# Kernel optimization log

Hardware: AMD Instinct MI355X
Metric: run time of the kernel (lower is better)

Reference implementation:

```python
import math
import jax
import jax.numpy as jnp
from jax import lax
import numpy as np


D_MODEL = 1024
BATCH = 8
SEQ = 4096
DEPTH = 1

GRID_W = 64
CTX_LEN = 256
RET_HEADS = 4
RET_DK = D_MODEL // RET_HEADS
RET_DV = 2 * RET_DK
RET_CHUNK = 128
DIFF_DH = 64
DIFF_HEADS = D_MODEL // (2 * DIFF_DH)
DIFF_BLOCK = 128
D_FF = ((8 * D_MODEL // 3 + 127) // 128) * 128
CONV_W = 3
ROPE_BASE = 10000.0
LN_EPS = 1e-5
RET_Q = RET_HEADS * RET_DK
RET_V = RET_HEADS * RET_DV
DIFF_QK = DIFF_HEADS * 2 * DIFF_DH
DIFF_V = DIFF_HEADS * 2 * DIFF_DH
IN_SIZES = (RET_Q, RET_Q, RET_V, RET_V, DIFF_QK, DIFF_QK, DIFF_V, D_MODEL, D_MODEL)
N_IN = 2 * RET_Q + 2 * RET_V + 2 * DIFF_QK + DIFF_V + 2 * D_MODEL


def layer_norm(x, g, b):
    xf = x.astype(jnp.float32)
    mu = xf.mean(-1, keepdims=True)
    var = jnp.mean(jnp.square(xf - mu), -1, keepdims=True)
    return ((xf - mu) * lax.rsqrt(var + LN_EPS) * g + b).astype(x.dtype)


def axial_rope(row, col, head_dim):
    half = head_dim // 2
    inv = ROPE_BASE ** (-(jnp.arange(0, half, 2, dtype=jnp.float32) / half))
    ang = jnp.concatenate([row[:, None] * inv, col[:, None] * inv], axis=-1)
    return jnp.cos(ang), jnp.sin(ang)


def apply_rope(x, cos, sin):
    d = x.shape[-1] // 2
    x1, x2 = x[..., :d], x[..., d:]
    return jnp.concatenate([x1 * cos - x2 * sin, x2 * cos + x1 * sin], axis=-1)


def split_in(p):
    offs = np.cumsum(IN_SIZES)[:-1].tolist()
    return jnp.split(p, offs, axis=-1)


def to_heads(t, n):
    B, T, _ = t.shape
    return t.reshape(B, T, n, -1).transpose(0, 2, 1, 3)


def merge_heads(t):
    B, H, T, d = t.shape
    return t.transpose(0, 2, 1, 3).reshape(B, T, H * d)


def diff_qk_heads(t):
    B, T, _ = t.shape
    return t.reshape(B, T, DIFF_HEADS, 2, DIFF_DH).transpose(0, 2, 3, 1, 4)


def project_heads(p, rope_ret=None, rope_dif=None):
    qr, kr, vr, gr, qd, kd, vd, gate_r, gate_d = split_in(p)
    qr, kr, vr = to_heads(qr, RET_HEADS), to_heads(kr, RET_HEADS), to_heads(vr, RET_HEADS)
    qd, kd = diff_qk_heads(qd), diff_qk_heads(kd)
    vd = to_heads(vd, DIFF_HEADS)
    if rope_ret is not None:
        qr, kr = apply_rope(qr, *rope_ret), apply_rope(kr, *rope_ret)
        qd, kd = apply_rope(qd, *rope_dif), apply_rope(kd, *rope_dif)
    return (qr, kr * RET_DK ** -0.5, vr, gr, qd * DIFF_DH ** -0.5, kd, vd, gate_r, gate_d)


def retention_chunked(q, k, v, log_g, s0):
    B, H, T, _ = q.shape
    dv = v.shape[-1]
    n = T // RET_CHUNK
    pos = jnp.arange(RET_CHUNK, dtype=jnp.float32)
    rel = pos[:, None] - pos[None, :]
    d_in = jnp.where(rel >= 0, jnp.exp(jnp.maximum(rel, 0.0) * log_g[:, None, None]), 0.0)
    d_q = jnp.exp((pos + 1.0) * log_g[:, None])[..., None]
    d_k = jnp.exp((RET_CHUNK - 1.0 - pos) * log_g[:, None])[..., None]
    d_s = jnp.exp(RET_CHUNK * log_g)[:, None, None]

    def chunks(t):
        return t.reshape(B, H, n, RET_CHUNK, t.shape[-1]).transpose(2, 0, 1, 3, 4)

    def step(s, qkv):
        qc, kc, vc = qkv
        inner = jnp.einsum('bhqd,bhkd->bhqk', qc, kc) * d_in
        y = jnp.einsum('bhqk,bhkv->bhqv', inner, vc) + jnp.einsum('bhqd,bhdv->bhqv', qc, s) * d_q
        s = s * d_s + jnp.einsum('bhkd,bhkv->bhdv', kc * d_k, vc)
        return s, y

    s_fin, ys = lax.scan(step, s0, (chunks(q), chunks(k), chunks(v)))
    return ys.transpose(1, 2, 0, 3, 4).reshape(B, H, T, dv), s_fin


def context_state(k, v, log_g, reverse):
    P = k.shape[2]
    pos = jnp.arange(P, dtype=jnp.float32)
    dist = pos if reverse else (P - 1.0) - pos
    w = jnp.exp(dist[None, :] * log_g[:, None])
    return jnp.einsum('bhtd,bhtv->bhdv', k * w[None, :, :, None], v)


def flip_t(t):
    return t[:, :, ::-1]


def diff_attention(q, k, v, lam):
    B, H, _, T, d = q.shape
    nb = T // DIFF_BLOCK
    qb = q.reshape(B, H, 2, nb, DIFF_BLOCK, d).transpose(3, 0, 1, 2, 4, 5)

    def one(qblk):
        s = jnp.einsum('bhcqd,bhckd->bhcqk', qblk, k)
        p = jax.nn.softmax(s, axis=-1)
        a = p[:, :, 0] - lam * p[:, :, 1]
        return jnp.einsum('bhqk,bhkv->bhqv', a, v)

    o = lax.map(one, qb)
    return o.transpose(1, 2, 0, 3, 4).reshape(B, H, T, v.shape[-1])


def retention_readout(y, g, w):
    mu = y.mean(-1, keepdims=True)
    var = jnp.mean(jnp.square(y - mu), -1, keepdims=True)
    y = merge_heads((y - mu) * lax.rsqrt(var + LN_EPS))
    return (jax.nn.silu(g) * y) @ w


def diff_readout(o, g_sub, lam_init, w):
    o = o * lax.rsqrt(jnp.mean(jnp.square(o), -1, keepdims=True) + LN_EPS) * g_sub * (1.0 - lam_init)
    return merge_heads(o) @ w


def merge_branches(y_ret, y_dif, gate_r, gate_d, b_gate, w_o):
    gr = jax.nn.sigmoid(gate_r + b_gate[:D_MODEL])
    gd = jax.nn.sigmoid(gate_d + b_gate[D_MODEL:])
    return (gr * y_ret + gd * y_dif) @ w_o


def dwconv_centred(a, w, b):
    pad = CONV_W // 2
    T = a.shape[1]
    ap = jnp.pad(a, ((0, 0), (pad, pad), (0, 0)))
    out = b
    for j in range(CONV_W):
        out = out + ap[:, j:j + T] * w[j]
    return out


def conv_ffn(h, w_up, conv_w, conv_b, w_down):
    u, gate = jnp.split(h @ w_up, 2, axis=-1)
    u = dwconv_centred(u, conv_w, conv_b)
    return (jax.nn.gelu(u, approximate=False) * gate) @ w_down


def setup_inputs(seed: int = 0) -> dict:
    key = jax.random.key(seed)
    ks = jax.random.split(key, 24)
    L, D = DEPTH, D_MODEL
    beta = (8.0 * DEPTH) ** -0.25

    def nrm(k, shape, scale):
        return scale * jax.random.normal(k, shape, jnp.float32)

    gamma0 = 1.0 - 2.0 ** (-5.0 - np.arange(RET_HEADS, dtype=np.float32))
    logit0 = jnp.asarray(np.log(gamma0 / (1.0 - gamma0)), jnp.float32)
    return {
        'x': nrm(ks[0], (BATCH, SEQ, D), 1.0),
        'c': nrm(ks[1], (BATCH, D), 1.0),
        'ctx': nrm(ks[2], (BATCH, CTX_LEN, D), 1.0),
        'c_ctx': nrm(ks[3], (D,), 1.0),
        'ln_in_g': 1.0 + nrm(ks[4], (D,), 0.02),
        'ln_in_b': nrm(ks[5], (D,), 0.02),
        'w_mod': nrm(ks[6], (L, D, 6 * D), 0.5 * D ** -0.5),
        'b_mod': nrm(ks[7], (L, 6 * D), 0.02),
        'w_in': nrm(ks[8], (L, D, N_IN), D ** -0.5),
        'b_gate': nrm(ks[9], (L, 2 * D), 0.02),
        'ret_decay_logit': logit0 + nrm(ks[10], (L, 2, RET_HEADS), 0.1),
        'diff_lambda': nrm(ks[11], (L, 4, DIFF_DH), 0.1),
        'diff_subln_g': 1.0 + nrm(ks[12], (L, 2 * DIFF_DH), 0.02),
        'w_ret_out': nrm(ks[13], (L, RET_V, D), RET_V ** -0.5),
        'w_diff_out': nrm(ks[14], (L, DIFF_V, D), DIFF_V ** -0.5),
        'w_o': nrm(ks[15], (L, D, D), beta * D ** -0.5),
        'ln1_g': 1.0 + nrm(ks[16], (L, D), 0.02),
        'ln1_b': nrm(ks[17], (L, D), 0.02),
        'w_up': nrm(ks[18], (L, D, 2 * D_FF), D ** -0.5),
        'conv_w': nrm(ks[19], (L, CONV_W, D_FF), CONV_W ** -0.5),
        'conv_b': nrm(ks[20], (L, D_FF), 0.02),
        'w_down': nrm(ks[21], (L, D_FF, D), beta * D_FF ** -0.5),
        'ln2_g': 1.0 + nrm(ks[22], (L, D), 0.02),
        'ln2_b': nrm(ks[23], (L, D), 0.02),
    }


def reference(x, c, ctx, c_ctx, ln_in_g, ln_in_b, w_mod, b_mod, w_in, b_gate, ret_decay_logit,
              diff_lambda, diff_subln_g, w_ret_out, w_diff_out, w_o, ln1_g, ln1_b,
              w_up, conv_w, conv_b, w_down, ln2_g, ln2_b):
    f32 = jnp.float32
    dtype = x.dtype
    S = x.shape[1]
    ROWS = S // GRID_W
    row = jnp.repeat(jnp.arange(ROWS, dtype=f32), GRID_W)
    col = jnp.tile(jnp.arange(GRID_W, dtype=f32), ROWS)
    rope_ret = axial_rope(row, col, RET_DK)
    rope_dif = axial_rope(row, col, DIFF_DH)
    alpha = (2.0 * DEPTH) ** 0.25

    x = layer_norm(x, ln_in_g, ln_in_b)
    xc = layer_norm(ctx, ln_in_g, ln_in_b)
    cond = jax.nn.silu(c)
    cond_ctx = jax.nn.silu(c_ctx)

    for i in range(DEPTH):
        ctx_out = i < DEPTH - 1
        lam_init = 0.8 - 0.6 * math.exp(-0.3 * i)
        mod = cond @ w_mod[i] + b_mod[i]
        mod_c = cond_ctx @ w_mod[i] + b_mod[i]
        sh1, sc1, g1, sh2, sc2, g2 = jnp.split(mod[:, None, :], 6, axis=-1)
        sh1c, sc1c, g1c, sh2c, sc2c, g2c = jnp.split(mod_c, 6)

        lq1, lk1, lq2, lk2 = diff_lambda[i].astype(f32)
        lam = jnp.exp(jnp.sum(lq1 * lk1)) - jnp.exp(jnp.sum(lq2 * lk2)) + lam_init
        log_g = jax.nn.log_sigmoid(ret_decay_logit[i].astype(f32))

        p = ((x * (1 + sc1) + sh1) @ w_in[i]).astype(f32)
        pc = ((xc * (1 + sc1c) + sh1c) @ w_in[i]).astype(f32)
        qr, kr, vr, gr, qd, kd, vd, gate_r, gate_d = project_heads(p, rope_ret, rope_dif)
        qr_c, kr_c, vr_c, gr_c, qd_c, kd_c, vd_c, gate_r_c, gate_d_c = project_heads(pc)

        if ctx_out:
            zeros = jnp.zeros(kr_c.shape[:2] + (RET_DK, RET_DV), f32)
            yc_f, s_f = retention_chunked(qr_c, kr_c, vr_c, log_g[0], zeros)
            yc_b, s_b = retention_chunked(flip_t(qr_c), flip_t(kr_c), flip_t(vr_c), log_g[1], zeros)
            yc_ret = yc_f + flip_t(yc_b)
        else:
            s_f = context_state(kr_c, vr_c, log_g[0], reverse=False)
            s_b = context_state(kr_c, vr_c, log_g[1], reverse=True)
        y_f, _ = retention_chunked(qr, kr, vr, log_g[0], s_f)
        y_b, _ = retention_chunked(flip_t(qr), flip_t(kr), flip_t(vr), log_g[1], s_b)
        y_ret = retention_readout(y_f + flip_t(y_b), gr, w_ret_out[i])

        k_all = jnp.concatenate([kd, kd_c], axis=3)
        v_all = jnp.concatenate([vd, vd_c], axis=2)
        y_dif = diff_readout(diff_attention(qd, k_all, v_all, lam), diff_subln_g[i], lam_init, w_diff_out[i])

        y_mix = merge_branches(y_ret, y_dif, gate_r, gate_d, b_gate[i], w_o[i]).astype(dtype)
        x = layer_norm(alpha * x + g1 * y_mix, ln1_g[i], ln1_b[i])

        if ctx_out:
            yc_r = retention_readout(yc_ret, gr_c, w_ret_out[i])
            yc_d = diff_readout(diff_attention(qd_c, kd_c, vd_c, lam), diff_subln_g[i], lam_init, w_diff_out[i])
            yc_mix = merge_branches(yc_r, yc_d, gate_r_c, gate_d_c, b_gate[i], w_o[i]).astype(dtype)
            xc = layer_norm(alpha * xc + g1c * yc_mix, ln1_g[i], ln1_b[i])

        y_ff = conv_ffn(x * (1 + sc2) + sh2, w_up[i], conv_w[i], conv_b[i], w_down[i])
        x = layer_norm(alpha * x + g2 * y_ff, ln2_g[i], ln2_b[i])
        if ctx_out:
            yc_ff = conv_ffn(xc * (1 + sc2c) + sh2c, w_up[i], conv_w[i], conv_b[i], w_down[i])
            xc = layer_norm(alpha * xc + g2c * yc_ff, ln2_g[i], ln2_b[i])

    return x
```

## Files before the change

### kernel.hip

```cpp
#include <hip/hip_runtime.h>
#include <hip/hip_cooperative_groups.h>
namespace cg = cooperative_groups;
#include <cstdio>
#include <cstdint>
#include <cmath>

typedef unsigned short bf16_t;
typedef short bf16x8 __attribute__((ext_vector_type(8)));
typedef float f32x4 __attribute__((ext_vector_type(4)));

constexpr int D = 1024, NB = 8, SEQ = 4096, CTX = 256, ML = NB * SEQ  , MC = NB * CTX  , MA = ML + MC  ;
constexpr int NIN = 11264, DFF = 2816;
constexpr int C_QR = 0, C_KR = 1024, C_VR = 2048, C_GR = 4096, C_QD = 6144, C_KD = 7168, C_VD = 8192, C_GATE = 9216;
constexpr float LN_EPS = 1e-5f;
constexpr float ALPHA = 1.189207115002721f;
constexpr float LAM_INIT = 0.2f;

constexpr size_t MiB = 1u << 20;
constexpr size_t WS_MOD = 0;
constexpr size_t WS_TAB = 256 * 1024;
constexpr size_t WS_SCAL = 320 * 1024;
constexpr size_t WS_BAR = 384 * 1024;
constexpr size_t WS_STATS = 512 * 1024;
constexpr size_t WS_RS = 1 * MiB;
constexpr size_t WS_WIN = 2 * MiB;
constexpr size_t WS_WRET = 24 * MiB;
constexpr size_t WS_WDIF = 28 * MiB;
constexpr size_t WS_WO = 30 * MiB;
constexpr size_t WS_WUP = 32 * MiB;
constexpr size_t WS_WDN = 43 * MiB;
constexpr size_t WS_XM = 50 * MiB;
constexpr size_t WS_R = 118 * MiB;
constexpr size_t WS_QR = WS_R;
constexpr size_t WS_KR = WS_R + 64 * MiB;
constexpr size_t WS_VR = WS_R + 132 * MiB;
constexpr size_t WS_SST = WS_R + 272 * MiB;
constexpr size_t WS_QD = WS_R;
constexpr size_t WS_KD = WS_R + 64 * MiB;
constexpr size_t WS_VD = WS_R + 132 * MiB;
constexpr size_t WS_OD = WS_R + 200 * MiB;
constexpr size_t WS_AD = WS_R + 328 * MiB;
constexpr size_t WS_SG = WS_R;
constexpr size_t WS_MR = WS_R + 128 * MiB;
constexpr size_t WS_MB = WS_R + 256 * MiB;
constexpr size_t WS_U = WS_R;
constexpr size_t WS_H = WS_R + 176 * MiB;
constexpr size_t WS_NEED = 512 * MiB;

__device__ __forceinline__ float bf2f(bf16_t v) { return __uint_as_float(((unsigned)v) << 16); }
__device__ __forceinline__ bf16_t f2bf(float f) { unsigned u = __float_as_uint(f); return (bf16_t)((u + 0x7fffu + ((u >> 16) & 1u)) >> 16); }
__device__ __forceinline__ float siluf(float x) { return x / (1.f + __expf(-x)); }
__device__ __forceinline__ float sigmf(float x) { return 1.f / (1.f + __expf(-x)); }
__device__ __forceinline__ float wave_sum(float v) {
#pragma unroll
    for (int o = 1; o < 64; o <<= 1) v += __shfl_xor(v, o);
    return v;
}

#define LAS __attribute__((address_space(3)))
__device__ __forceinline__ unsigned pk2(float lo, float hi) { return (unsigned)f2bf(lo) | ((unsigned)f2bf(hi) << 16); }
typedef unsigned v4u __attribute__((ext_vector_type(4)));
template <int MAP>
__device__ __forceinline__ void transpose_item(const float* __restrict__ W, int K, int N, bf16_t* __restrict__ WT, float* scr, int item, int lane) {
    const int nblk = N / 32, kb = item / nblk, nb = item % nblk, k0 = 64 * kb, n0 = 32 * nb;
    int s0 = n0;
    if (MAP == 1) { if (n0 >= C_QD && n0 < C_QD + 2048) { const int r = n0 - C_QD, t = r >> 8, p = r & 255, bj = p >> 7, qq = p & 127; s0 = C_QD + t * 256 + 64 * (qq >> 5) + 32 * bj; } }
    if (MAP == 2) { const int t = n0 >> 8, p = n0 & 255; s0 = p < 128 ? 128 * t + p : 2816 + 128 * t + (p - 128); }
#pragma unroll 8
    for (int i = 0; i < 32; ++i) { const int kk = 2 * i + (lane >> 5); scr[kk * 33 + (lane & 31)] = W[(size_t)(k0 + kk) * N + s0 + (lane & 31)]; }
    __builtin_amdgcn_s_waitcnt(0xC07F); __builtin_amdgcn_wave_barrier();
    const int c = lane & 7;
#pragma unroll
    for (int j = 0; j < 4; ++j) { const int n = (lane >> 3) + 8 * j; const float* s = scr + (8 * c) * 33 + n;
        v4u o; o.x = pk2(s[0 * 33], s[1 * 33]); o.y = pk2(s[2 * 33], s[3 * 33]); o.z = pk2(s[4 * 33], s[5 * 33]); o.w = pk2(s[6 * 33], s[7 * 33]);
        *(v4u*)(WT + (size_t)(n0 + n) * K + k0 + 8 * c) = o; }
    __builtin_amdgcn_s_waitcnt(0xC07F); __builtin_amdgcn_wave_barrier();
}


struct Ctx { int tid, lane, wave, bx, G, gw, NGW, gt, NGT; unsigned char* lds; };

__device__ __forceinline__ void d_mod(const Ctx& C, const float* __restrict__ c, const float* __restrict__ cctx, const float* __restrict__ wmod,
                                      const float* __restrict__ bmod, float* __restrict__ MOD) {
    if (C.bx >= 192) return;
    float* sc = (float*)C.lds;
    float* red = sc + 9 * 1024;
    for (int i = C.tid; i < 9 * 1024; i += 512) { const int r = i >> 10, k = i & 1023; const float v = r < 8 ? c[r * 1024 + k] : cctx[k]; sc[i] = siluf(v); }
    __syncthreads();
    for (int grp = C.bx; grp < 192; grp += C.G) {
        const int col = C.tid & 31, ks = C.tid >> 5, j = grp * 32 + col;
        float acc[9];
#pragma unroll
        for (int r = 0; r < 9; ++r) acc[r] = 0.f;
        for (int k = ks * 64; k < ks * 64 + 64; ++k) { const float w = wmod[(size_t)k * 6144 + j];
#pragma unroll
            for (int r = 0; r < 9; ++r) acc[r] += sc[r * 1024 + k] * w; }
#pragma unroll
        for (int r = 0; r < 9; ++r) red[(ks * 9 + r) * 32 + col] = acc[r];
        __syncthreads();
        if (C.tid < 288) { const int r = C.tid >> 5, cc = C.tid & 31; float a = bmod[grp * 32 + cc];
#pragma unroll
            for (int s = 0; s < 16; ++s) a += red[(s * 9 + r) * 32 + cc];
            MOD[r * 6144 + grp * 32 + cc] = a; }
        __syncthreads();
    }
}

__device__ __forceinline__ void sincos_acc(float ang, float& cs, float& sn) {
    const double TWO_PI = 6.283185307179586476925286766559;
    double a = (double)ang; const double k = rint(a / TWO_PI); double r = a - k * TWO_PI;
    const double r2 = r * r;
    double s = 1.0, c = 1.0;
#pragma unroll
    for (int n = 13; n >= 1; --n) { s = 1.0 - s * r2 / (double)((2 * n) * (2 * n + 1)); c = 1.0 - c * r2 / (double)((2 * n - 1) * (2 * n)); }
    sn = (float)(r * s); cs = (float)c;
}
__device__ __forceinline__ void d_tables(const Ctx& C, const float* __restrict__ logit, const float* __restrict__ dlam, float* __restrict__ TAB, float* __restrict__ SCAL) {
    if (C.bx == C.G - 1) {
        if (C.tid < 64) { float a = dlam[C.tid] * dlam[64 + C.tid], b = dlam[128 + C.tid] * dlam[192 + C.tid];
            a = wave_sum(a); b = wave_sum(b);
            if (C.tid == 0) SCAL[0] = expf(a) - expf(b) + LAM_INIT;
        } else if (C.tid < 72) { const float x = logit[C.tid - 64]; SCAL[1 + C.tid - 64] = fminf(x, 0.f) - log1pf(expf(-fabsf(x))); }
    }
    for (int i = C.gt; i < 64 * 64 + 64 * 16; i += C.NGT) {
        if (i < 4096) { const int p = i >> 6, f = i & 63; const float inv = powf(10000.f, -((float)(2 * f) / 128.f)); float cs, sn; sincos_acc((float)p * inv, cs, sn); TAB[i] = cs; TAB[4096 + i] = sn; }
        else { const int q = i - 4096, p = q >> 4, f = q & 15; const float inv = powf(10000.f, -((float)(2 * f) / 32.f)); float cs, sn; sincos_acc((float)p * inv, cs, sn); TAB[8192 + q] = cs; TAB[8192 + 1024 + q] = sn; }
    }
}

__device__ __forceinline__ void d_lnmod(const Ctx& C, const float* __restrict__ x, const float* __restrict__ ctx, const float* __restrict__ g, const float* __restrict__ bb,
                                        const float* __restrict__ MOD, bf16_t* __restrict__ XM, float* __restrict__ STATS) {
    const int lane = C.lane;
    for (int row = C.gw; row < MA; row += C.NGW) {
        const float* src = row < ML ? x + (size_t)row * D : ctx + (size_t)(row - ML) * D;
        const int mr = row < ML ? row / SEQ : 8;
        const float* sh = MOD + mr * 6144; const float* sc = sh + 1024;
        f32x4 v[4]; float s = 0.f;
#pragma unroll
        for (int j = 0; j < 4; ++j) { v[j] = *(const f32x4*)(src + j * 256 + lane * 4); s += (v[j].x + v[j].y) + (v[j].z + v[j].w); }
        const float mean = wave_sum(s) * (1.f / D); float s2 = 0.f;
#pragma unroll
        for (int j = 0; j < 4; ++j) { v[j] = v[j] - mean; s2 += (v[j].x * v[j].x + v[j].y * v[j].y) + (v[j].z * v[j].z + v[j].w * v[j].w); }
        const float rstd = 1.f / sqrtf(wave_sum(s2) * (1.f / D) + LN_EPS);
        if (row < ML && lane == 0) { STATS[row * 2] = mean; STATS[row * 2 + 1] = rstd; }
#pragma unroll
        for (int j = 0; j < 4; ++j) { const int c0 = j * 256 + lane * 4;
            const f32x4 gg = *(const f32x4*)(g + c0), bv = *(const f32x4*)(bb + c0), s1 = *(const f32x4*)(sc + c0), h1 = *(const f32x4*)(sh + c0);
            const f32x4 xn = v[j] * rstd * gg + bv; const f32x4 o = xn * (s1 + 1.f) + h1;
            ushort4 w; w.x = f2bf(o.x); w.y = f2bf(o.y); w.z = f2bf(o.z); w.w = f2bf(o.w);
            *(ushort4*)(XM + (size_t)row * D + c0) = w; }
    }
}

template <class Epi>
__device__ __forceinline__ void d_gemm(const Ctx& C, const bf16_t* __restrict__ A, int lda, const bf16_t* __restrict__ Bt, int ldb, int M, int N, int K, const Epi& epi) {
    const int fr = C.lane & 15, fq = C.lane >> 4, ntn = N / 256, nt = (M / 128) * ntn;
    for (int t = C.bx; t < nt; t += C.G) {
        const int row0 = (t / ntn) * 128 + (C.wave >> 2) * 64, col0 = (t % ntn) * 256 + (C.wave & 3) * 64;
        f32x4 acc[4][4];
#pragma unroll
        for (int i = 0; i < 4; ++i)
#pragma unroll
            for (int j = 0; j < 4; ++j) acc[i][j] = (f32x4){0.f, 0.f, 0.f, 0.f};
        const bf16_t* Ap = A + (size_t)(row0 + fr) * lda + fq * 8;
        const bf16_t* Bp = Bt + (size_t)(col0 + fr) * ldb + fq * 8;
        for (int k0 = 0; k0 < K; k0 += 32) {
            bf16x8 a[4], b[4];
#pragma unroll
            for (int i = 0; i < 4; ++i) { a[i] = *(const bf16x8*)(Ap + (size_t)i * 16 * lda + k0); b[i] = *(const bf16x8*)(Bp + (size_t)i * 16 * ldb + k0); }
#pragma unroll
            for (int i = 0; i < 4; ++i)
#pragma unroll
                for (int j = 0; j < 4; ++j) acc[i][j] = __builtin_amdgcn_mfma_f32_16x16x32_bf16(a[i], b[j], acc[i][j], 0, 0, 0);
        }
#pragma unroll
        for (int i = 0; i < 4; ++i)
#pragma unroll
            for (int j = 0; j < 4; ++j)
#pragma unroll
                for (int r = 0; r < 4; ++r) epi(row0 + i * 16 + fq * 4 + r, col0 + j * 16 + fr, acc[i][j][r]);
    }
}

struct EpiRetQKV { bf16_t *QR, *KR, *VR;
    __device__ __forceinline__ void operator()(int r, int c, float v) const {
        if (c < 1024) { if (r < ML) QR[(size_t)r * 1024 + c] = f2bf(v); }
        else if (c < 2048) KR[(size_t)r * 1024 + (c - 1024)] = f2bf(v * 0.0625f);
        else VR[(size_t)r * 2048 + (c - 2048)] = f2bf(v); } };
struct EpiDifQKV { bf16_t *QD, *KD, *VD;
    __device__ __forceinline__ void operator()(int r, int c, float v) const {
        if (c < 1024) { if (r < ML) QD[(size_t)r * 1024 + c] = f2bf(v * 0.125f); }
        else if (c < 2048) KD[(size_t)r * 1024 + (c - 1024)] = f2bf(v);
        else VD[(size_t)r * 1024 + (c - 2048)] = f2bf(v); } };
struct EpiGr { bf16_t* YR; const float* RS;
    __device__ __forceinline__ void operator()(int r, int c, float v) const {
        const int h = c >> 9; const float mu = RS[(r * 4 + h) * 2], rs = RS[(r * 4 + h) * 2 + 1];
        const size_t o = (size_t)r * 2048 + c; const float yn = (bf2f(YR[o]) - mu) * rs; YR[o] = f2bf(siluf(v) * yn); } };
struct EpiGate { bf16_t* SG; const float* bg;
    __device__ __forceinline__ void operator()(int r, int c, float v) const { SG[(size_t)r * 2048 + c] = f2bf(sigmf(v + bg[c])); } };
struct EpiMr { float* MR; const bf16_t* SG;
    __device__ __forceinline__ void operator()(int r, int c, float v) const { MR[(size_t)r * 1024 + c] = bf2f(SG[(size_t)r * 2048 + c]) * v; } };
struct EpiMb { bf16_t* MB; const float* MR; const bf16_t* SG;
    __device__ __forceinline__ void operator()(int r, int c, float v) const { MB[(size_t)r * 1024 + c] = f2bf(MR[(size_t)r * 1024 + c] + bf2f(SG[(size_t)r * 2048 + 1024 + c]) * v); } };
struct EpiZ1 { float* Z; const float* x; const float* STATS; const float* g; const float* b; const float* MOD;
    __device__ __forceinline__ void operator()(int r, int c, float v) const {
        const float xn = (x[(size_t)r * 1024 + c] - STATS[r * 2]) * STATS[r * 2 + 1] * g[c] + b[c];
        Z[(size_t)r * 1024 + c] = ALPHA * xn + MOD[(r / SEQ) * 6144 + 2048 + c] * v; } };
struct EpiUG { bf16_t* UG;
    __device__ __forceinline__ void operator()(int r, int c, float v) const { UG[(size_t)r * 5632 + c] = f2bf(v); } };
struct EpiZ2 { float* Z; const float* MOD;
    __device__ __forceinline__ void operator()(int r, int c, float v) const { const size_t o = (size_t)r * 1024 + c; Z[o] = ALPHA * Z[o] + MOD[(r / SEQ) * 6144 + 5120 + c] * v; } };

__device__ __forceinline__ void d_rope_ret(const Ctx& C, bf16_t* __restrict__ X, const float* __restrict__ TAB) {
    for (int idx = C.gt; idx < ML * 512; idx += C.NGT) {
        const int row = idx >> 9, p = idx & 511, h = p >> 7, j = p & 127;
        const int t = row & (SEQ - 1), pr = t >> 6, pc = t & 63;
        const int ti = j < 64 ? pr * 64 + j : pc * 64 + (j - 64);
        const float cs = TAB[ti], sn = TAB[4096 + ti];
        bf16_t* a = X + (size_t)row * 1024 + h * 256 + j;
        const float x1 = bf2f(a[0]), x2 = bf2f(a[128]);
        a[0] = f2bf(x1 * cs - x2 * sn); a[128] = f2bf(x2 * cs + x1 * sn);
    }
}
__device__ __forceinline__ void d_rope_dif(const Ctx& C, bf16_t* __restrict__ X, const float* __restrict__ TAB) {
    for (int idx = C.gt; idx < ML * 512; idx += C.NGT) {
        const int row = idx >> 9, p = idx & 511, blk = p >> 5, j = p & 31;
        const int t = row & (SEQ - 1), pr = t >> 6, pc = t & 63;
        const int ti = j < 16 ? pr * 16 + j : pc * 16 + (j - 16);
        const float cs = TAB[8192 + ti], sn = TAB[8192 + 1024 + ti];
        bf16_t* a = X + (size_t)row * 1024 + blk * 64 + j;
        const float x1 = bf2f(a[0]), x2 = bf2f(a[32]);
        a[0] = f2bf(x1 * cs - x2 * sn); a[32] = f2bf(x2 * cs + x1 * sn);
    }
}

__device__ __forceinline__ void d_ret_naive(const Ctx& C, const bf16_t* __restrict__ QR, const bf16_t* __restrict__ KR, const bf16_t* __restrict__ VR,
                                            bf16_t* __restrict__ YR, float* __restrict__ Sg, const float* __restrict__ SCAL) {
    bf16_t* qs = (bf16_t*)C.lds; bf16_t* ks = qs + 128 * 256; bf16_t* vs = ks + 128 * 256; bf16_t* Ps = qs;
    const int tid = C.tid;
    for (int bid = C.bx; bid < 256; bid += C.G) {
    const int vsl = bid & 7, h = (bid >> 3) & 3, b = bid >> 5;
    float* S = Sg + (size_t)bid * 16384;
    const float lgf = SCAL[1 + h], lgb = SCAL[5 + h];
    const int c = tid & 63, g8 = tid >> 6;
    for (int pass = 0; pass < 2; ++pass) {
        const float lg = pass ? lgb : lgf;
        for (int i = 0; i < 32; ++i) S[(g8 * 32 + i) * 64 + c] = 0.f;
        __syncthreads();
        for (int step = 0; step < 34; ++step) {
            const bool lat = step >= 2;
            int tz = 0; asm volatile("" : "+v"(tz));
            int rowbase;
            if (!lat) { const int cc = pass ? 1 - step : step; rowbase = ML + b * CTX + cc * 128; }
            else { const int n = pass ? 33 - step : step - 2; rowbase = b * SEQ + n * 128; }
            for (int p = tid; p < 128 * 32; p += 512) { const int r = p >> 5, ch = p & 31;
                *(bf16x8*)(ks + r * 256 + ch * 8) = *(const bf16x8*)(KR + (size_t)(rowbase + r) * 1024 + h * 256 + ch * 8);
                if (lat) *(bf16x8*)(qs + r * 256 + ch * 8) = *(const bf16x8*)(QR + (size_t)(rowbase + r) * 1024 + h * 256 + ch * 8); }
            for (int p = tid; p < 128 * 8; p += 512) { const int r = p >> 3, ch = p & 7;
                *(bf16x8*)(vs + r * 64 + ch * 8) = *(const bf16x8*)(VR + (size_t)(rowbase + r) * 2048 + h * 512 + vsl * 64 + ch * 8); }
            __syncthreads();
            if (lat) {
                float yacc[16];
#pragma unroll
                for (int ii = 0; ii < 16; ++ii) { const int i = g8 * 16 + ii + tz; float a = 0.f;
#pragma unroll 2
                    for (int d = 0; d < 256; ++d) a += bf2f(qs[i * 256 + d]) * bf2f(f2bf(S[d * 64 + c]));
                    yacc[ii] = a * __expf(lg * (pass ? (float)(128 - i) : (float)(i + 1))); }
                if (pass == 0) {
                    const int j = (tid & 127) + tz, g4 = tid >> 7; float pv[32];
#pragma unroll
                    for (int ii = 0; ii < 32; ++ii) { const int i = g4 * 32 + ii; float a = 0.f;
#pragma unroll 2
                        for (int d = 0; d < 256; ++d) a += bf2f(qs[i * 256 + d]) * bf2f(ks[j * 256 + d]);
                        const float m = i > j ? __expf(lgf * (float)(i - j)) : (i < j ? __expf(lgb * (float)(j - i)) : 2.f);
                        pv[ii] = a * m; }
                    __syncthreads();
#pragma unroll
                    for (int ii = 0; ii < 32; ++ii) Ps[(g4 * 32 + ii) * 128 + j] = f2bf(pv[ii]);
                    __syncthreads();
#pragma unroll
                    for (int ii = 0; ii < 16; ++ii) { const int i = g8 * 16 + ii; float a = 0.f;
#pragma unroll 2
                        for (int jj = 0; jj < 128; ++jj) a += bf2f(Ps[i * 128 + jj]) * bf2f(vs[jj * 64 + c]);
                        yacc[ii] += a; }
                }
#pragma unroll
                for (int ii = 0; ii < 16; ++ii) { const int i = g8 * 16 + ii; bf16_t* yp = YR + (size_t)(rowbase + i) * 2048 + h * 512 + vsl * 64 + c;
                    if (pass == 0) *yp = f2bf(yacc[ii]); else *yp = f2bf(bf2f(*yp) + yacc[ii]); }
            }
            const float ds = __expf(lg * 128.f);
            float acc[32];
#pragma unroll
            for (int i = 0; i < 32; ++i) acc[i] = 0.f;
#pragma unroll 1
            for (int jj = 0; jj < 128; ++jj) { const float vv = bf2f(f2bf(bf2f(vs[jj * 64 + c]) * __expf(lg * (pass ? (float)(jj + tz) : (float)(127 - jj + tz)))));
#pragma unroll
                for (int i = 0; i < 32; ++i) acc[i] += bf2f(ks[jj * 256 + g8 * 32 + i]) * vv; }
            __syncthreads();
#pragma unroll
            for (int i = 0; i < 32; ++i) { float* sp = S + (g8 * 32 + i) * 64 + c; *sp = *sp * ds + acc[i]; }
            __syncthreads();
        }
    }
    }
}

constexpr int ATTN_NAIVE_LDS = 64 * 64 * 2 + 64 * 128 * 2 + 64 * 65 * 4;
__device__ __forceinline__ void d_attn_naive(const Ctx& C, const bf16_t* __restrict__ QD, const bf16_t* __restrict__ KD, const bf16_t* __restrict__ VD, bf16_t* __restrict__ OD) {
    const int half = C.tid >> 8, tid = C.tid & 255, qi = tid >> 2, part = tid & 3;
    unsigned char* base = C.lds + half * ATTN_NAIVE_LDS;
    bf16_t* Ks = (bf16_t*)base; bf16_t* Vs = Ks + 64 * 64; float* Pm = (float*)(Vs + 64 * 128);
    for (int vb2 = C.bx; vb2 < 4096; vb2 += C.G) {
        const int vb = vb2 * 2 + half;
        const int qb = vb & 63, cc = (vb >> 6) & 1, h = (vb >> 7) & 7, b = vb >> 10;
        const int qrow = b * SEQ + qb * 64 + qi;
        float q[64];
#pragma unroll
        for (int d = 0; d < 64; ++d) q[d] = bf2f(QD[(size_t)qrow * 1024 + h * 128 + cc * 64 + d]);
        float o[32];
#pragma unroll
        for (int e = 0; e < 32; ++e) o[e] = 0.f;
        float m = -1e30f, l = 0.f;
        for (int kt = 0; kt < 68; ++kt) {
            const int krow0 = kt < 64 ? b * SEQ + kt * 64 : ML + b * CTX + (kt - 64) * 64;
            for (int p = tid; p < 64 * 8; p += 256) { const int r = p >> 3, ch = p & 7; *(bf16x8*)(Ks + r * 64 + ch * 8) = *(const bf16x8*)(KD + (size_t)(krow0 + r) * 1024 + h * 128 + cc * 64 + ch * 8); }
            for (int p = tid; p < 64 * 16; p += 256) { const int r = p >> 4, ch = p & 15; *(bf16x8*)(Vs + r * 128 + ch * 8) = *(const bf16x8*)(VD + (size_t)(krow0 + r) * 1024 + h * 128 + ch * 8); }
            __syncthreads();
            float s[16]; float mx = -1e30f;
#pragma unroll
            for (int jj = 0; jj < 16; ++jj) { const int j = part * 16 + jj; float a = 0.f;
#pragma unroll
                for (int d = 0; d < 64; ++d) a += q[d] * bf2f(Ks[j * 64 + d]);
                s[jj] = a; mx = fmaxf(mx, a); }
            mx = fmaxf(mx, __shfl_xor(mx, 1)); mx = fmaxf(mx, __shfl_xor(mx, 2));
            const float mn = fmaxf(m, mx), al = __expf(m - mn); m = mn;
            float ps = 0.f;
#pragma unroll
            for (int jj = 0; jj < 16; ++jj) { const float p = __expf(s[jj] - mn); ps += p; Pm[qi * 65 + part * 16 + jj] = bf2f(f2bf(p)); }
            l = l * al + ps;
#pragma unroll
            for (int e = 0; e < 32; ++e) o[e] *= al;
            __syncthreads();
            for (int j = 0; j < 64; ++j) { const float p = Pm[qi * 65 + j];
#pragma unroll
                for (int e = 0; e < 32; ++e) o[e] += p * bf2f(Vs[j * 128 + part * 32 + e]); }
            __syncthreads();
        }
        l += __shfl_xor(l, 1); l += __shfl_xor(l, 2);
        const float il = 1.f / l;
#pragma unroll
        for (int e = 0; e < 32; ++e) OD[(size_t)qrow * 2048 + h * 256 + cc * 128 + part * 32 + e] = f2bf(o[e] * il);
    }
}

__device__ __forceinline__ void d_prep_diff(const Ctx& C, const bf16_t* __restrict__ OD, const float* __restrict__ gsub, const float* __restrict__ SCAL, bf16_t* __restrict__ AD) {
    const int t = C.tid & 255, h = t >> 5, l = t & 31; const float lam = SCAL[0];
    for (int r2 = C.bx; r2 < ML / 2; r2 += C.G) {
        const int row = r2 * 2 + (C.tid >> 8);
        float a[4]; float ss = 0.f;
#pragma unroll
        for (int i = 0; i < 4; ++i) { const int e = l * 4 + i; a[i] = bf2f(OD[(size_t)row * 2048 + h * 256 + e]) - lam * bf2f(OD[(size_t)row * 2048 + h * 256 + 128 + e]); ss += a[i] * a[i]; }
#pragma unroll
        for (int o = 1; o < 32; o <<= 1) ss += __shfl_xor(ss, o);
        const float rs = 1.f / sqrtf(ss * (1.f / 128.f) + LN_EPS);
#pragma unroll
        for (int i = 0; i < 4; ++i) { const int e = l * 4 + i; AD[(size_t)row * 1024 + h * 128 + e] = f2bf(a[i] * rs * gsub[e] * (1.f - LAM_INIT)); }
    }
}
__device__ __forceinline__ void d_ret_stats(const Ctx& C, const bf16_t* __restrict__ YR, float* __restrict__ RS) {
    for (int it = C.gw; it < ML * 4; it += C.NGW) {
        const int row = it >> 2, h = it & 3;
        float v[8]; float s = 0.f;
#pragma unroll
        for (int i = 0; i < 8; ++i) { v[i] = bf2f(YR[(size_t)row * 2048 + h * 512 + C.lane * 8 + i]); s += v[i]; }
        const float mu = wave_sum(s) * (1.f / 512.f); float s2 = 0.f;
#pragma unroll
        for (int i = 0; i < 8; ++i) { const float d = v[i] - mu; s2 += d * d; }
        const float var = wave_sum(s2) * (1.f / 512.f);
        if (C.lane == 0) { RS[it * 2] = mu; RS[it * 2 + 1] = 1.f / sqrtf(var + LN_EPS); }
    }
}

__device__ __forceinline__ void d_ln_rows(const Ctx& C, float* __restrict__ Z, const float* __restrict__ g, const float* __restrict__ bb, const float* __restrict__ MOD, bf16_t* __restrict__ XM) {
    const int lane = C.lane;
    for (int row = C.gw; row < ML; row += C.NGW) {
        float* src = Z + (size_t)row * D;
        f32x4 v[4]; float s = 0.f;
#pragma unroll
        for (int j = 0; j < 4; ++j) { v[j] = *(const f32x4*)(src + j * 256 + lane * 4); s += (v[j].x + v[j].y) + (v[j].z + v[j].w); }
        const float mean = wave_sum(s) * (1.f / D); float s2 = 0.f;
#pragma unroll
        for (int j = 0; j < 4; ++j) { v[j] = v[j] - mean; s2 += (v[j].x * v[j].x + v[j].y * v[j].y) + (v[j].z * v[j].z + v[j].w * v[j].w); }
        const float rstd = 1.f / sqrtf(wave_sum(s2) * (1.f / D) + LN_EPS);
        const float* sh = MOD + (row / SEQ) * 6144 + 3072; const float* sc = sh + 1024;
#pragma unroll
        for (int j = 0; j < 4; ++j) { const int c0 = j * 256 + lane * 4;
            const f32x4 gg = *(const f32x4*)(g + c0), bv = *(const f32x4*)(bb + c0);
            const f32x4 xn = v[j] * rstd * gg + bv; *(f32x4*)(src + c0) = xn;
            if (XM) { const f32x4 s1 = *(const f32x4*)(sc + c0), h1 = *(const f32x4*)(sh + c0); const f32x4 o = xn * (s1 + 1.f) + h1;
                ushort4 w; w.x = f2bf(o.x); w.y = f2bf(o.y); w.z = f2bf(o.z); w.w = f2bf(o.w); *(ushort4*)(XM + (size_t)row * D + c0) = w; } }
    }
}

__device__ __forceinline__ void d_convgate(const Ctx& C, const bf16_t* __restrict__ UG, int row_off, const float* __restrict__ cw, const float* __restrict__ cb, bf16_t* __restrict__ H) {
    for (int idx = C.gt; idx < (ML / 2) * DFF; idx += C.NGT) {
        const int lr = idx / DFF, f = idx % DFF, row = row_off + lr, t = row & (SEQ - 1);
        const int uc = (f >> 7) * 256 + (f & 127);
        float u = cb[f] + cw[DFF + f] * bf2f(UG[(size_t)lr * 5632 + uc]);
        if (t > 0) u += cw[f] * bf2f(UG[(size_t)(lr - 1) * 5632 + uc]);
        if (t < SEQ - 1) u += cw[2 * DFF + f] * bf2f(UG[(size_t)(lr + 1) * 5632 + uc]);
        const float ge = 0.5f * u * (1.f + erff(u * 0.70710678118654752f));
        H[(size_t)row * DFF + f] = f2bf(ge * bf2f(UG[(size_t)lr * 5632 + uc + 128]));
    }
}

namespace pg8 {
#define PG8_LAS __attribute__((address_space(3)))
typedef unsigned short bf16_t;
typedef short bf16x8 __attribute__((ext_vector_type(8)));
typedef float f32x4 __attribute__((ext_vector_type(4)));
typedef unsigned u32x4 __attribute__((ext_vector_type(4)));
constexpr int BM = 256, BK = 64, HALF = 128, HTB = HALF * BK * 2  , STAGE_BYTES = 8 * HTB, NXCD = 8, WGM = 8;

__host__ __device__ __forceinline__ int lds_byte(int r, int c) { const int st = (r >> 4) * 2 + (c >> 5), rr = r & 15, cc = c & 31, ob = rr * 64 + cc * 2; return st * 1024 + (ob ^ (((ob >> 9) & 1) << 5)); }
__host__ __device__ __forceinline__ void stage_rc(int b, int& R, int& C) { const int st = b / 1024, sb = b % 1024, swz = sb ^ (((sb >> 9) & 1) << 5); R = (st >> 1) * 16 + swz / 64; C = (st & 1) * 32 + (swz % 64) / 2; }
__host__ __device__ __forceinline__ int perm32(int rho) { const int n = rho >> 4, i = rho & 15; return 8 * (i >> 2) + 4 * n + (i & 3); }

struct Unit { int pm, pn; };
struct Gemm { const bf16_t* A; const bf16_t* Bt; int M, N, K; };

struct StaticOrder {
    int nM, nN, nwg, G, c;
    __host__ __device__ void init(int M, int N, int G_, int c_) { nM = M / BM; nN = N / BM; nwg = nM * nN; G = G_; c = c_; }
    __host__ __device__ bool next(int i, Unit& u) const {
        const long L = (long)i * G + c; if (L >= nwg) return false;
        int wgid = (int)L; { const int q = nwg / NXCD, r = nwg % NXCD, xcd = wgid % NXCD, off = wgid / NXCD; wgid = (xcd < r ? xcd * (q + 1) : r * (q + 1) + (xcd - r) * q) + off; }
        const int nig = WGM * nN, gid = wgid / nig, fm = gid * WGM, gsz = (nM - fm) < WGM ? (nM - fm) : WGM;
        u.pm = fm + ((wgid % nig) % gsz); u.pn = (wgid % nig) / gsz; return true;
    }
    __device__ __forceinline__ void a_ready(const Unit&) const {}
    __device__ __forceinline__ void done(const Unit&) const {}
};

template <class Epi, class Sched, bool ALIGN_EPI = false, bool SP2 = false>
__device__ __forceinline__ void gemm_phase(PG8_LAS unsigned char* lds, const Gemm g, const Sched& S, const Epi& E) {
    int tid_ = threadIdx.x; asm volatile("" : "+v"(tid_));
    const int tid = tid_, wid = __builtin_amdgcn_readfirstlane(tid >> 6), lane = tid & 63, wr = wid >> 2, wc = wid & 3, fr = lane & 15, fq = lane >> 4;
    const int K = g.K, nt = K / BK;
    unsigned voffA[2], voffB[2];
#pragma unroll
    for (int i = 0; i < 2; ++i) { int R, C; stage_rc(tid * 16 + i * 8192, R, C); const int Rb = Epi::PERM ? ((R & ~31) + perm32(R & 31)) : R;
        voffA[i] = (unsigned)(R * K + C) * 2u; voffB[i] = (unsigned)(Rb * K + C) * 2u; }
    const size_t kstep = (size_t)(BK * 2);
    const size_t hstep = (size_t)HALF * K * 2;
    const size_t tstep = 2 * hstep;
    const unsigned ldsw = (unsigned)wid * 1024u;
    const int aoff = lds_byte(wr * 64 + fr, fq * 8), boff = lds_byte(wc * 32 + fr, fq * 8);
#define PG8_SA(b, h) (((b) * 2 + (h)) * HTB)
#define PG8_SB(b, h) ((4 + (b) * 2 + (h)) * HTB)
#define PG8_STAGE(bufoff, gbase, voff) do { _Pragma("unroll") for (int _i = 0; _i < 2; ++_i) \
        __builtin_amdgcn_global_load_lds((const unsigned*)((const char*)(gbase) + (voff)[_i]), (PG8_LAS unsigned*)(lds + (bufoff) + ldsw + _i * 8192), 16, 0, 0); } while (0)
#define PG8_LDA(dst, b, h) do { _Pragma("unroll") for (int m = 0; m < 4; ++m) _Pragma("unroll") for (int k = 0; k < 2; ++k) dst[m][k] = *(const PG8_LAS bf16x8*)(lds + PG8_SA(b, h) + aoff + m * 2048 + k * 1024); } while (0)
#define PG8_LDB(dst, b, h) do { _Pragma("unroll") for (int n = 0; n < 2; ++n) _Pragma("unroll") for (int k = 0; k < 2; ++k) dst[n][k] = *(const PG8_LAS bf16x8*)(lds + PG8_SB(b, h) + boff + n * 2048 + k * 1024); } while (0)
#define PG8_MMA(ai, bj, At, Bt) do { __builtin_amdgcn_s_setprio(1); _Pragma("unroll") for (int m = 0; m < 4; ++m) _Pragma("unroll") for (int n = 0; n < 2; ++n) _Pragma("unroll") for (int k = 0; k < 2; ++k) \
        acc[ai][bj][m][n] = __builtin_amdgcn_mfma_f32_16x16x32_bf16(Bt[n][k], At[m][k], acc[ai][bj][m][n], 0, 0, 0); __builtin_amdgcn_s_setprio(0); } while (0)
#define PG8_WAIT_V(n) asm volatile("s_waitcnt vmcnt(" #n ")" ::: "memory")
#define PG8_WAIT_L(n) asm volatile("s_waitcnt lgkmcnt(" #n ")" ::: "memory")
#define PG8_BAR __builtin_amdgcn_s_barrier()
#define PG8_SCHED __builtin_amdgcn_sched_barrier(0)
    Unit cur, nxt; int ui = 0;
    if (!S.next(0, cur)) return;
    f32x4 acc[2][2][4][2];
#pragma unroll
    for (int a = 0; a < 2; ++a)
#pragma unroll
        for (int b = 0; b < 2; ++b)
#pragma unroll
            for (int m = 0; m < 4; ++m)
#pragma unroll
                for (int n = 0; n < 2; ++n) acc[a][b][m][n] = (f32x4){0.f, 0.f, 0.f, 0.f};
    bf16x8 At[4][2], B0[2][2], B1[2][2];
    const char* cA = (const char*)g.A + (size_t)cur.pm * tstep; const char* cB = (const char*)g.Bt + (size_t)cur.pn * tstep;
    S.a_ready(cur);
    if constexpr (SP2) {
        PG8_STAGE(PG8_SB(0, 0), cB, voffB); PG8_STAGE(PG8_SB(0, 1), cB + hstep, voffB); PG8_STAGE(PG8_SA(0, 0), cA, voffA); PG8_STAGE(PG8_SA(0, 1), cA + hstep, voffA);
        if (wr == 1) PG8_BAR;
        PG8_WAIT_V(2); PG8_BAR;
        PG8_STAGE(PG8_SB(1, 0), cB + kstep, voffB); PG8_STAGE(PG8_SA(1, 0), cA + kstep, voffA); PG8_STAGE(PG8_SB(1, 1), cB + hstep + kstep, voffB);
        PG8_WAIT_V(6); PG8_BAR;
    } else {
        PG8_STAGE(PG8_SB(0, 0), cB, voffB); PG8_STAGE(PG8_SA(0, 0), cA, voffA); PG8_STAGE(PG8_SB(0, 1), cB + hstep, voffB); PG8_STAGE(PG8_SA(0, 1), cA + hstep, voffA);
        if (wr == 1) PG8_BAR;
        PG8_WAIT_V(4); PG8_BAR;
        PG8_STAGE(PG8_SB(1, 0), cB + kstep, voffB); PG8_STAGE(PG8_SA(1, 0), cA + kstep, voffA); PG8_STAGE(PG8_SB(1, 1), cB + hstep + kstep, voffB);
        PG8_WAIT_V(6); PG8_BAR;
    }
    for (;;) {
        const bool has_next = S.next(ui + 1, nxt);
        const char* nA = has_next ? (const char*)g.A + (size_t)nxt.pm * tstep : cA; const char* nB = has_next ? (const char*)g.Bt + (size_t)nxt.pn * tstep : cB;
        for (int t = 0; t < nt; t += 2) {
            const bool last = (t == nt - 2);
            const char* a1 = cA + (size_t)(t + 1) * kstep;
            const char* a2 = last ? nA : cA + (size_t)(t + 2) * kstep; const char* b2 = last ? nB : cB + (size_t)(t + 2) * kstep;
            const char* a3 = a2 + kstep; const char* b3 = b2 + kstep;
            if (last && has_next) S.a_ready(nxt);
            if constexpr (SP2) {
            PG8_LDB(B0, 0, 0); PG8_LDB(B1, 0, 1); PG8_SCHED; PG8_LDA(At, 0, 0); PG8_STAGE(PG8_SA(1, 1), a1 + hstep, voffA);
            PG8_WAIT_V(8); PG8_WAIT_L(0); PG8_BAR; PG8_MMA(0, 0, At, B0); PG8_MMA(0, 1, At, B1); PG8_BAR; PG8_SCHED;
            PG8_LDA(At, 0, 1); PG8_STAGE(PG8_SB(0, 0), b2, voffB); PG8_STAGE(PG8_SB(0, 1), b2 + hstep, voffB); PG8_STAGE(PG8_SA(0, 0), a2, voffA);
            PG8_WAIT_V(8); PG8_WAIT_L(0); PG8_BAR; PG8_MMA(1, 0, At, B0); PG8_MMA(1, 1, At, B1); PG8_BAR; PG8_SCHED;
            PG8_LDB(B0, 1, 0); PG8_LDB(B1, 1, 1); PG8_SCHED; PG8_LDA(At, 1, 0); PG8_STAGE(PG8_SA(0, 1), a2 + hstep, voffA);
            PG8_WAIT_V(8); PG8_WAIT_L(0); PG8_BAR; PG8_MMA(0, 0, At, B0); PG8_MMA(0, 1, At, B1); PG8_BAR; PG8_SCHED;
            PG8_LDA(At, 1, 1); PG8_STAGE(PG8_SB(1, 0), b3, voffB); PG8_STAGE(PG8_SB(1, 1), b3 + hstep, voffB); PG8_STAGE(PG8_SA(1, 0), a3, voffA);
            PG8_WAIT_V(8); PG8_WAIT_L(0); PG8_BAR; PG8_MMA(1, 0, At, B0); PG8_MMA(1, 1, At, B1); PG8_BAR; PG8_SCHED;
            } else {
            PG8_LDB(B0, 0, 0); PG8_SCHED; PG8_LDA(At, 0, 0); PG8_STAGE(PG8_SA(1, 1), a1 + hstep, voffA);
            PG8_WAIT_L(8); PG8_BAR; PG8_WAIT_L(0); PG8_MMA(0, 0, At, B0); PG8_BAR; PG8_SCHED;
            PG8_LDB(B1, 0, 1); PG8_STAGE(PG8_SB(0, 0), b2, voffB);
            PG8_BAR; PG8_WAIT_L(0); PG8_MMA(0, 1, At, B1); PG8_BAR;
            PG8_LDA(At, 0, 1); PG8_STAGE(PG8_SA(0, 0), a2, voffA);
            PG8_BAR; PG8_WAIT_L(0); PG8_MMA(1, 0, At, B0); PG8_BAR; PG8_SCHED;
            PG8_STAGE(PG8_SB(0, 1), b2 + hstep, voffB);
            PG8_WAIT_V(6); PG8_BAR; PG8_MMA(1, 1, At, B1); PG8_BAR;
            PG8_LDB(B0, 1, 0); PG8_SCHED; PG8_LDA(At, 1, 0); PG8_STAGE(PG8_SA(0, 1), a2 + hstep, voffA);
            PG8_WAIT_L(8); PG8_BAR; PG8_WAIT_L(0); PG8_MMA(0, 0, At, B0); PG8_BAR; PG8_SCHED;
            PG8_LDB(B1, 1, 1); PG8_STAGE(PG8_SB(1, 0), b3, voffB);
            PG8_BAR; PG8_WAIT_L(0); PG8_MMA(0, 1, At, B1); PG8_BAR;
            PG8_LDA(At, 1, 1); PG8_STAGE(PG8_SA(1, 0), a3, voffA);
            PG8_BAR; PG8_WAIT_L(0); PG8_MMA(1, 0, At, B0); PG8_BAR; PG8_SCHED;
            PG8_STAGE(PG8_SB(1, 1), b3 + hstep, voffB);
            PG8_WAIT_V(6); PG8_BAR; PG8_MMA(1, 1, At, B1); PG8_BAR;
            }
        }
        if constexpr (ALIGN_EPI) { if (wr == 0) PG8_BAR; }
        if constexpr (!Epi::AFTER_DRAIN) { E(acc, cur, wr, wc, fr, fq); S.done(cur); }
        if (!has_next) break;
#pragma unroll
        for (int a = 0; a < 2; ++a)
#pragma unroll
            for (int b = 0; b < 2; ++b)
#pragma unroll
                for (int m = 0; m < 4; ++m)
#pragma unroll
                    for (int n = 0; n < 2; ++n) acc[a][b][m][n] = (f32x4){0.f, 0.f, 0.f, 0.f};
        cur = nxt; cA = nA; cB = nB; ++ui;
        if constexpr (ALIGN_EPI) { if (wr == 1) PG8_BAR; }
    }
    PG8_WAIT_V(0);
    if constexpr (!ALIGN_EPI) { if (wr == 0) PG8_BAR; }
    PG8_BAR;
    if constexpr (Epi::AFTER_DRAIN) { E.fused(acc, cur, wr, wc, fr, fq, lds, wid, lane); S.done(cur); }
#undef PG8_SA
#undef PG8_SB
#undef PG8_STAGE
#undef PG8_LDA
#undef PG8_LDB
#undef PG8_MMA
#undef PG8_WAIT_V
#undef PG8_WAIT_L
#undef PG8_BAR
#undef PG8_SCHED
}
}


typedef unsigned u32x4 __attribute__((ext_vector_type(4)));
typedef float f32x2_t __attribute__((ext_vector_type(2))); typedef __bf16 bf16x2_t __attribute__((ext_vector_type(2)));
__device__ __forceinline__ unsigned cvtpk(float lo, float hi) { f32x2_t v = {lo, hi}; bf16x2_t b = __builtin_convertvector(v, bf16x2_t); return __builtin_bit_cast(unsigned, b); }
__device__ __forceinline__ u32x4 pack8(const f32x4& a, const f32x4& b) { u32x4 w; w.x = cvtpk(a[0], a[1]); w.y = cvtpk(a[2], a[3]); w.z = cvtpk(b[0], b[1]); w.w = cvtpk(b[2], b[3]); return w; }
__device__ __forceinline__ void unpack8(const u32x4& w, f32x4& a, f32x4& b) {
    a[0] = __uint_as_float(w.x << 16); a[1] = __uint_as_float(w.x & 0xffff0000u); a[2] = __uint_as_float(w.y << 16); a[3] = __uint_as_float(w.y & 0xffff0000u);
    b[0] = __uint_as_float(w.z << 16); b[1] = __uint_as_float(w.z & 0xffff0000u); b[2] = __uint_as_float(w.w << 16); b[3] = __uint_as_float(w.w & 0xffff0000u); }
typedef const f32x4 (&AccT)[2][2][4][2];
#define EPI_ROWS for (int ai = 0; ai < 2; ++ai) _Pragma("unroll") for (int m = 0; m < 4; ++m)

struct FEpiRetQKV { static constexpr bool PERM = true, AFTER_DRAIN = false; bf16_t *QR, *KR, *VR; const float* TAB;
    __device__ __forceinline__ void operator()(AccT acc, const pg8::Unit& u, int wr, int wc, int fr, int fq) const {
        const int row0 = u.pm * 256 + wr * 64 + fr, j0 = wc * 32 + 8 * fq;
        if (u.pn < 8) {
            const bool isq = u.pn < 4; const int h = u.pn & 3;
            if (isq && u.pm >= ML / 256) return;
            bf16_t* dst = (isq ? QR : KR) + h * 256 + j0; const float sc = isq ? 1.f : 0.0625f;
            const bool lat = u.pm < ML / 256, byrow = j0 < 64;
#define ROPE_ROW(ai, m) do { const int row = row0 + (ai) * 128 + (m) * 16; \
                const f32x4 x1a = acc[ai][0][m][0], x1b = acc[ai][0][m][1], x2a = acc[ai][1][m][0], x2b = acc[ai][1][m][1]; \
                const f32x4 o1a = (x1a * c0 - x2a * s0) * sc, o1b = (x1b * c1 - x2b * s1) * sc, o2a = (x2a * c0 + x1a * s0) * sc, o2b = (x2b * c1 + x1b * s1) * sc; \
                bf16_t* rp = dst + (size_t)row * 1024; *(u32x4*)rp = pack8(o1a, o1b); *(u32x4*)(rp + PAIRD) = pack8(o2a, o2b); } while (0)
#define ROPE_TAB(t_) f32x4 c0 = {1.f, 1.f, 1.f, 1.f}, c1 = c0, s0 = {0.f, 0.f, 0.f, 0.f}, s1 = s0; \
                if (lat) { const int t = (t_) & (SEQ - 1), p = byrow ? (t >> 6) : (t & 63); const float* tp = TBASE + p * TSTR + TOFF; \
                    c0 = *(const f32x4*)tp; c1 = *(const f32x4*)(tp + 4); s0 = *(const f32x4*)(tp + TSIN); s1 = *(const f32x4*)(tp + TSIN + 4); }
#define PAIRD 128
#define TBASE TAB
#define TSTR 64
#define TOFF (j0 & 63)
#define TSIN 4096
            if (byrow) {
#pragma unroll
                for (int ai = 0; ai < 2; ++ai) { ROPE_TAB(row0 + ai * 128)
#pragma unroll
                    for (int m = 0; m < 4; ++m) ROPE_ROW(ai, m); }
            } else {
#pragma unroll
                for (int m = 0; m < 4; ++m) { ROPE_TAB(row0 + m * 16)
#pragma unroll
                    for (int ai = 0; ai < 2; ++ai) ROPE_ROW(ai, m); }
            }
#undef PAIRD
#undef TBASE
#undef TSTR
#undef TOFF
#undef TSIN
        } else {
            bf16_t* dst = VR + (u.pn - 8) * 256 + j0;
#pragma unroll
            EPI_ROWS { bf16_t* rp = dst + (size_t)(row0 + ai * 128 + m * 16) * 2048; *(u32x4*)rp = pack8(acc[ai][0][m][0], acc[ai][0][m][1]); *(u32x4*)(rp + 128) = pack8(acc[ai][1][m][0], acc[ai][1][m][1]); }
        }
    } };
constexpr float QSCALE = 0.125f;
struct FEpiDifQKV { static constexpr bool PERM = true, AFTER_DRAIN = false; bf16_t *QD, *KD, *VD; const float* TAB;
    __device__ __forceinline__ void operator()(AccT acc, const pg8::Unit& u, int wr, int wc, int fr, int fq) const {
        const int row0 = u.pm * 256 + wr * 64 + fr, j0 = wc * 32 + 8 * fq;
        if (u.pn < 8) {
            const bool isq = u.pn < 4; const int tl = u.pn & 3;
            if (isq && u.pm >= ML / 256) return;
            const int dd0 = 8 * fq;
            bf16_t* dst = (isq ? QD : KD) + tl * 256 + wc * 64 + dd0; const float sc = isq ? QSCALE : 1.f;
            const bool lat = u.pm < ML / 256, byrow = dd0 < 16;
#define PAIRD 32
#define TBASE (TAB + 8192)
#define TSTR 16
#define TOFF (dd0 & 15)
#define TSIN 1024
            if (byrow) {
#pragma unroll
                for (int ai = 0; ai < 2; ++ai) { ROPE_TAB(row0 + ai * 128)
#pragma unroll
                    for (int m = 0; m < 4; ++m) ROPE_ROW(ai, m); }
            } else {
#pragma unroll
                for (int m = 0; m < 4; ++m) { ROPE_TAB(row0 + m * 16)
#pragma unroll
                    for (int ai = 0; ai < 2; ++ai) ROPE_ROW(ai, m); }
            }
#undef PAIRD
#undef TBASE
#undef TSTR
#undef TOFF
#undef TSIN
        } else {
            bf16_t* dst = VD + (u.pn - 8) * 256 + j0;
#pragma unroll
            EPI_ROWS { bf16_t* rp = dst + (size_t)(row0 + ai * 128 + m * 16) * 1024; *(u32x4*)rp = pack8(acc[ai][0][m][0], acc[ai][0][m][1]); *(u32x4*)(rp + 128) = pack8(acc[ai][1][m][0], acc[ai][1][m][1]); }
        }
    } };
__device__ __forceinline__ f32x4 silu4(const f32x4& v) { f32x4 r; r[0] = siluf(v[0]); r[1] = siluf(v[1]); r[2] = siluf(v[2]); r[3] = siluf(v[3]); return r; }
__device__ __forceinline__ f32x4 sigm4(const f32x4& v) { f32x4 r; r[0] = sigmf(v[0]); r[1] = sigmf(v[1]); r[2] = sigmf(v[2]); r[3] = sigmf(v[3]); return r; }
struct FEpiGr { static constexpr bool PERM = true, AFTER_DRAIN = false; bf16_t* YR; const float* RS;
    __device__ __forceinline__ void operator()(AccT acc, const pg8::Unit& u, int wr, int wc, int fr, int fq) const {
        const int row0 = u.pm * 256 + wr * 64 + fr, j0 = wc * 32 + 8 * fq, h = u.pn >> 1;
#pragma unroll
        EPI_ROWS { const int row = row0 + ai * 128 + m * 16; const float mu = RS[(row * 4 + h) * 2], rs = RS[(row * 4 + h) * 2 + 1];
            bf16_t* rp = YR + (size_t)row * 2048 + u.pn * 256 + j0;
#pragma unroll
            for (int bj = 0; bj < 2; ++bj) { f32x4 ya, yb; unpack8(*(const u32x4*)(rp + bj * 128), ya, yb);
                *(u32x4*)(rp + bj * 128) = pack8(silu4(acc[ai][bj][m][0]) * ((ya - mu) * rs), silu4(acc[ai][bj][m][1]) * ((yb - mu) * rs)); } }
    } };
struct FEpiGate { static constexpr bool PERM = true, AFTER_DRAIN = false; bf16_t* SG; const float* bg;
    __device__ __forceinline__ void operator()(AccT acc, const pg8::Unit& u, int wr, int wc, int fr, int fq) const {
        const int row0 = u.pm * 256 + wr * 64 + fr, c0 = u.pn * 256 + wc * 32 + 8 * fq;
        f32x4 bv[2][2];
#pragma unroll
        for (int bj = 0; bj < 2; ++bj) { bv[bj][0] = *(const f32x4*)(bg + c0 + bj * 128); bv[bj][1] = *(const f32x4*)(bg + c0 + bj * 128 + 4); }
#pragma unroll
        EPI_ROWS { bf16_t* rp = SG + (size_t)(row0 + ai * 128 + m * 16) * 2048 + c0;
#pragma unroll
            for (int bj = 0; bj < 2; ++bj) *(u32x4*)(rp + bj * 128) = pack8(sigm4(acc[ai][bj][m][0] + bv[bj][0]), sigm4(acc[ai][bj][m][1] + bv[bj][1])); }
    } };
struct FEpiMr { static constexpr bool PERM = true, AFTER_DRAIN = false; float* MR; const bf16_t* SG;
    __device__ __forceinline__ void operator()(AccT acc, const pg8::Unit& u, int wr, int wc, int fr, int fq) const {
        const int row0 = u.pm * 256 + wr * 64 + fr, c0 = u.pn * 256 + wc * 32 + 8 * fq;
#pragma unroll
        EPI_ROWS { const int row = row0 + ai * 128 + m * 16;
#pragma unroll
            for (int bj = 0; bj < 2; ++bj) { f32x4 ga, gb; unpack8(*(const u32x4*)(SG + (size_t)row * 2048 + c0 + bj * 128), ga, gb);
                float* op = MR + (size_t)row * 1024 + c0 + bj * 128; *(f32x4*)op = ga * acc[ai][bj][m][0]; *(f32x4*)(op + 4) = gb * acc[ai][bj][m][1]; } }
    } };
struct FEpiMb { static constexpr bool PERM = true, AFTER_DRAIN = false; bf16_t* MB; const float* MR; const bf16_t* SG;
    __device__ __forceinline__ void operator()(AccT acc, const pg8::Unit& u, int wr, int wc, int fr, int fq) const {
        const int row0 = u.pm * 256 + wr * 64 + fr, c0 = u.pn * 256 + wc * 32 + 8 * fq;
#pragma unroll
        EPI_ROWS { const int row = row0 + ai * 128 + m * 16;
#pragma unroll
            for (int bj = 0; bj < 2; ++bj) { f32x4 ga, gb; unpack8(*(const u32x4*)(SG + (size_t)row * 2048 + 1024 + c0 + bj * 128), ga, gb);
                const float* ip = MR + (size_t)row * 1024 + c0 + bj * 128;
                *(u32x4*)(MB + (size_t)row * 1024 + c0 + bj * 128) = pack8(*(const f32x4*)ip + ga * acc[ai][bj][m][0], *(const f32x4*)(ip + 4) + gb * acc[ai][bj][m][1]); } }
    } };
struct FEpiZ1 { static constexpr bool PERM = true, AFTER_DRAIN = false; float* Z; const float* x; const float* STATS; const float* g; const float* b; const float* MOD;
    __device__ __forceinline__ void operator()(AccT acc, const pg8::Unit& u, int wr, int wc, int fr, int fq) const {
        const int row0 = u.pm * 256 + wr * 64 + fr, c0 = u.pn * 256 + wc * 32 + 8 * fq;
        const float* g1 = MOD + (u.pm / (SEQ / 256)) * 6144 + 2048;
#pragma unroll
        for (int bj = 0; bj < 2; ++bj)
#pragma unroll
            for (int n = 0; n < 2; ++n) { const int c = c0 + bj * 128 + n * 4; const f32x4 gg = *(const f32x4*)(g + c), bb = *(const f32x4*)(b + c), gm = *(const f32x4*)(g1 + c);
#pragma unroll
                EPI_ROWS { const int row = row0 + ai * 128 + m * 16; const float mu = STATS[row * 2], rs = STATS[row * 2 + 1];
                    const f32x4 xv = *(const f32x4*)(x + (size_t)row * 1024 + c); const f32x4 xn = (xv - mu) * rs * gg + bb;
                    *(f32x4*)(Z + (size_t)row * 1024 + c) = xn * ALPHA + gm * acc[ai][bj][m][n]; } }
    } };
struct FEpiUG { static constexpr bool PERM = true, AFTER_DRAIN = false; bf16_t* U; bf16_t* G;
    __device__ __forceinline__ void operator()(AccT acc, const pg8::Unit& u, int wr, int wc, int fr, int fq) const {
        const int row0 = u.pm * 256 + wr * 64 + fr, c0 = u.pn * 128 + wc * 32 + 8 * fq;
#pragma unroll
        EPI_ROWS { const size_t o = (size_t)(row0 + ai * 128 + m * 16) * DFF + c0; *(u32x4*)(U + o) = pack8(acc[ai][0][m][0], acc[ai][0][m][1]); *(u32x4*)(G + o) = pack8(acc[ai][1][m][0], acc[ai][1][m][1]); }
    } };
struct FEpiZ2 { static constexpr bool PERM = true, AFTER_DRAIN = false; float* Z; const float* MOD;
    __device__ __forceinline__ void operator()(AccT acc, const pg8::Unit& u, int wr, int wc, int fr, int fq) const {
        const int row0 = u.pm * 256 + wr * 64 + fr, c0 = u.pn * 256 + wc * 32 + 8 * fq;
        const float* g2 = MOD + (u.pm / (SEQ / 256)) * 6144 + 5120;
#pragma unroll
        for (int bj = 0; bj < 2; ++bj)
#pragma unroll
            for (int n = 0; n < 2; ++n) { const int c = c0 + bj * 128 + n * 4; const f32x4 gm = *(const f32x4*)(g2 + c);
#pragma unroll
                EPI_ROWS { float* zp = Z + (size_t)(row0 + ai * 128 + m * 16) * 1024 + c; *(f32x4*)zp = *(const f32x4*)zp * ALPHA + gm * acc[ai][bj][m][n]; } }
    } };
template <class Epi> __device__ __forceinline__ void fast_gemm(unsigned char* lds, const bf16_t* A, const bf16_t* Bt, int M, int N, int K, const Epi& E) {
    pg8::Gemm g{A, Bt, M, N, K}; pg8::StaticOrder S; S.init(M, N, (int)gridDim.x, (int)blockIdx.x);
    pg8::gemm_phase<Epi, pg8::StaticOrder, true, true>((PG8_LAS unsigned char*)lds, g, S, E);
    __syncthreads();
}

namespace fa {
using bf16x8 = __attribute__((ext_vector_type(8))) short;
using s16x4  = __attribute__((ext_vector_type(4))) short;
using f32x16 = __attribute__((ext_vector_type(16))) float;
using u32x4  = __attribute__((ext_vector_type(4))) unsigned;
constexpr int NW = 8, QBLK = 32, KVBLK = 64, LD = 1024, NT = 68;
constexpr float THR = 8.f;
constexpr int SHM_V = KVBLK * 128 * 2, SHM_K = KVBLK * 64 * 2;
constexpr int OFF_K = 2 * SHM_V, OFF_WS = OFF_K + 2 * SHM_K, OFF_OST = OFF_WS + NW * 64 * 4, SHM_ATTN = OFF_OST + NW * 8192;
#define KSWZ64(row, colB) ((row) * 128 + ((colB) ^ ((((row) >> 1) & 7) << 4)))
#define SBAR() __builtin_amdgcn_sched_barrier(0)
__device__ __forceinline__ int crow(int r, int hi) { return (r & 3) + 8 * (r >> 2) + 4 * hi; }
__device__ __forceinline__ unsigned cvtpk(float lo, float hi) { unsigned r; asm volatile("v_cvt_pk_bf16_f32 %0, %1, %2" : "=v"(r) : "v"(lo), "v"(hi)); return r; }
__device__ __forceinline__ void partialSM(f32x16& p0, f32x16& p1, float& m_reg, float& mn, float& alpha) {
  constexpr float C = 1.4426950408889634f;
  float pmax = p0[0];
#pragma unroll
  for (int r = 1; r < 16; ++r) pmax = fmaxf(pmax, p0[r]);
#pragma unroll
  for (int r = 0; r < 16; ++r) pmax = fmaxf(pmax, p1[r]);
  { auto rr = __builtin_amdgcn_permlane32_swap(__float_as_uint(pmax), __float_as_uint(pmax), false, false);
    pmax = fmaxf(__uint_as_float(rr[0]), __uint_as_float(rr[1])); }
  if (__builtin_expect(__all(pmax - m_reg <= THR), 1)) { mn = m_reg; alpha = 1.f; }
  else { mn = fmaxf(m_reg, pmax); alpha = __builtin_amdgcn_exp2f((m_reg - mn) * C); m_reg = mn; }
  float mnC = -mn * C;
#pragma unroll
  for (int r = 0; r < 16; ++r) p0[r] = fmaf(p0[r], C, mnC);
#pragma unroll
  for (int r = 0; r < 16; ++r) p1[r] = fmaf(p1[r], C, mnC);
#pragma unroll
  for (int r = 0; r < 16; ++r) p0[r] = __builtin_amdgcn_exp2f(p0[r]);
}
__device__ __forceinline__ void finishSM(f32x16& p0, f32x16& p1, float alpha, float& l_reg, bf16x8& pa0, bf16x8& pa1, bf16x8& pa2, bf16x8& pa3) {
#pragma unroll
  for (int r = 0; r < 16; ++r) p1[r] = __builtin_amdgcn_exp2f(p1[r]);
  float ps = 0;
#pragma unroll
  for (int r = 0; r < 16; ++r) ps += p0[r];
#pragma unroll
  for (int r = 0; r < 16; ++r) ps += p1[r];
  { auto rr = __builtin_amdgcn_permlane32_swap(__float_as_uint(ps), __float_as_uint(ps), false, false);
    ps = __uint_as_float(rr[0]) + __uint_as_float(rr[1]); }
  l_reg = l_reg * alpha + ps;
#define PK4(P, BASE, OUT) do { unsigned a0 = cvtpk(P[BASE + 0], P[BASE + 1]), a1 = cvtpk(P[BASE + 2], P[BASE + 3]);   \
    unsigned b0 = cvtpk(P[BASE + 4], P[BASE + 5]), b1 = cvtpk(P[BASE + 6], P[BASE + 7]);                              \
    auto r0 = __builtin_amdgcn_permlane32_swap(a0, b0, false, false); auto r1 = __builtin_amdgcn_permlane32_swap(a1, b1, false, false); \
    u32x4 w = {r0[0], r1[0], r0[1], r1[1]}; OUT = *reinterpret_cast<bf16x8*>(&w); } while (0)
  PK4(p0, 0, pa0); PK4(p0, 8, pa1); PK4(p1, 0, pa2); PK4(p1, 8, pa3);
#undef PK4
}
__device__ __forceinline__ void qkt(f32x16& p0, f32x16& p1, const char* Ks, const bf16x8* qr, int r32, int hi) {
  p0 = f32x16{}; p1 = f32x16{};
#pragma unroll
  for (int d0 = 0; d0 < 4; ++d0) { const int cb = (d0 * 16 + hi * 8) * 2;
    bf16x8 b0 = *reinterpret_cast<const bf16x8*>(Ks + KSWZ64(r32, cb));
    bf16x8 b1 = *reinterpret_cast<const bf16x8*>(Ks + KSWZ64(32 + r32, cb));
    p0 = __builtin_amdgcn_mfma_f32_32x32x16_bf16(b0, qr[d0], p0, 0, 0, 0);
    p1 = __builtin_amdgcn_mfma_f32_32x32x16_bf16(b1, qr[d0], p1, 0, 0, 0); }
}
__device__ __forceinline__ int v_st(int k, int c) { const int kk = (k & ~0xC) | ((k & 4) << 1) | ((k & 8) >> 1); return ((kk >> 3) * 4 + (c >> 5)) * 512 + ((kk & 7) * 32 + (c & 31)) * 2; }
__device__ __forceinline__ int v_rd_base(int lane) { return ((lane & 3) << 3) | (((lane >> 2) & 3) << 6) | (((lane >> 4) & 1) << 5) | (((lane >> 5) & 1) << 8); }
constexpr int v_rd_off(int d0, int ks, int half) { return d0 * 512 + ks * 4096 + half * 2048; }
template <int OFF> __device__ __forceinline__ s16x4 tr_read(int vb) { s16x4 r; asm volatile("ds_read_b64_tr_b16 %0, %1 offset:%2" : "=&v"(r) : "v"(vb), "i"(OFF) : "memory"); return r; }
template <int D0> __device__ __forceinline__ void pv_one(f32x16& od, int vb, bf16x8 pa0, bf16x8 pa1, bf16x8 pa2, bf16x8 pa3) {
  const s16x4 l0 = tr_read<v_rd_off(D0, 0, 0)>(vb), h0 = tr_read<v_rd_off(D0, 0, 1)>(vb), l1 = tr_read<v_rd_off(D0, 1, 0)>(vb), h1 = tr_read<v_rd_off(D0, 1, 1)>(vb);
  const s16x4 l2 = tr_read<v_rd_off(D0, 2, 0)>(vb), h2 = tr_read<v_rd_off(D0, 2, 1)>(vb), l3 = tr_read<v_rd_off(D0, 3, 0)>(vb), h3 = tr_read<v_rd_off(D0, 3, 1)>(vb);
  asm volatile("s_waitcnt lgkmcnt(0)" ::: "memory"); SBAR();
#define PK(L, H) (bf16x8){L[0], L[1], L[2], L[3], H[0], H[1], H[2], H[3]}
  od = __builtin_amdgcn_mfma_f32_32x32x16_bf16(pa0, PK(l0, h0), od, 0, 0, 0);
  od = __builtin_amdgcn_mfma_f32_32x32x16_bf16(pa1, PK(l1, h1), od, 0, 0, 0);
  od = __builtin_amdgcn_mfma_f32_32x32x16_bf16(pa2, PK(l2, h2), od, 0, 0, 0);
  od = __builtin_amdgcn_mfma_f32_32x32x16_bf16(pa3, PK(l3, h3), od, 0, 0, 0);
#undef PK
}
__device__ __forceinline__ void pv_d0(f32x16* o, int vb, bf16x8 pa0, bf16x8 pa1, bf16x8 pa2, bf16x8 pa3) {
  pv_one<0>(o[0], vb, pa0, pa1, pa2, pa3); pv_one<1>(o[1], vb, pa0, pa1, pa2, pa3); pv_one<2>(o[2], vb, pa0, pa1, pa2, pa3); pv_one<3>(o[3], vb, pa0, pa1, pa2, pa3);
}

__device__ __forceinline__ void attn_unit(int b, int h, int qb, const bf16_t* __restrict__ QD, const bf16_t* __restrict__ KD, const bf16_t* __restrict__ VD, bf16_t* __restrict__ AD,
                                          float lam, const float* __restrict__ gsub, char* lds) {
  int tid_ = threadIdx.x; asm volatile("" : "+v"(tid_));
  const int tid = tid_, wid = tid >> 6, lane = tid & 63, r32 = lane & 31, hi = lane >> 5;
  char* V_lds = lds; char* K_lds = lds + OFF_K;
  float* ws = (float*)(lds + OFF_WS) + wid * 64; float* li_l = ws; float* al_l = ws + 32;
  char* ost = lds + OFF_OST + wid * 8192;
  const long qrow0 = (long)b * SEQ + qb * 256;
  const int sr = tid >> 4, sc = (tid & 15) * 8, vst0 = v_st(sr, sc);
  const int kr = tid >> 3, kc = (tid & 7) * 8, kst = KSWZ64(kr, kc * 2);
  const int koff = kr * LD + kc, voff = sr * LD + sc;
  const int vb0 = (int)(uintptr_t)V_lds + v_rd_base(lane);
#pragma unroll 1
  for (int c = 0; c < 2; ++c) {
    float m_reg = -1e30f, l_reg = 0; f32x16 o[4] = {}; bf16x8 qr[4];
    const bf16_t* Qw = QD + (qrow0 + wid * QBLK + r32) * LD + h * 128 + c * 64 + hi * 8;
#pragma unroll
    for (int d0 = 0; d0 < 4; ++d0) qr[d0] = *reinterpret_cast<const bf16x8*>(Qw + d0 * 16);
    const bf16_t* Kl = KD + (long)b * SEQ * LD + h * 128 + c * 64;
    const bf16_t* Kc = KD + ((long)ML + b * CTX) * LD + h * 128 + c * 64;
    const bf16_t* Vl = VD + (long)b * SEQ * LD + h * 128;
    const bf16_t* Vc = VD + ((long)ML + b * CTX) * LD + h * 128;
    constexpr int SDEPTH = 2;
    struct { bf16x8 vs0, vs1, ks; } sr_[SDEPTH];
#define SLOAD(i, j) do { const long to_ = ((j) < 64) ? (long)(j) * (64 * LD) : (long)((j) - 64) * (64 * LD); const bf16_t* kp_ = ((j) < 64 ? Kl : Kc) + to_; const bf16_t* vp_ = ((j) < 64 ? Vl : Vc) + to_; \
    sr_[i].vs0 = *reinterpret_cast<const bf16x8*>(vp_ + voff); sr_[i].vs1 = *reinterpret_cast<const bf16x8*>(vp_ + voff + 32 * LD); sr_[i].ks = *reinterpret_cast<const bf16x8*>(kp_ + koff); } while (0)
#define SWRITE(bb, i) do { *(bf16x8*)(V_lds + (bb) * SHM_V + vst0) = sr_[i].vs0; *(bf16x8*)(V_lds + (bb) * SHM_V + vst0 + 8192) = sr_[i].vs1; *(bf16x8*)(K_lds + (bb) * SHM_K + kst) = sr_[i].ks; } while (0)
#define SWAIT() do { if constexpr (SDEPTH == 2) asm volatile("s_waitcnt vmcnt(3)" ::: "memory"); else asm volatile("s_waitcnt vmcnt(0)" ::: "memory"); } while (0)
#define RESC(a) do { if (__any((a) < 1.f)) { if (hi == 0) al_l[r32] = (a); asm volatile("s_waitcnt lgkmcnt(0)" ::: "memory"); \
    _Pragma("unroll") for (int d = 0; d < 4; ++d) _Pragma("unroll") for (int r = 0; r < 16; ++r) o[d][r] *= al_l[crow(r, hi)]; } } while (0)
    f32x16 pA0, pA1, pB0, pB1; float mnA, mnB, alA, alB; bf16x8 pa0, pa1, pa2, pa3;
    constexpr int SE = 0, SO = SDEPTH - 1;
    SLOAD(SE, 0); asm volatile("s_waitcnt vmcnt(0)" ::: "memory"); SWRITE(0, SE); __syncthreads();
    qkt(pA0, pA1, K_lds, qr, r32, hi); partialSM(pA0, pA1, m_reg, mnA, alA);
    SLOAD(SO, 1); if constexpr (SDEPTH == 2) SLOAD(SE, 2);
    SWAIT(); SWRITE(1, SO); __syncthreads();
    for (int j = 1; j + 1 < NT; j += 2) {
      SBAR(); qkt(pB0, pB1, K_lds + SHM_K, qr, r32, hi);
      finishSM(pA0, pA1, alA, l_reg, pa0, pa1, pa2, pa3); SBAR();
      SLOAD(SO, j + SDEPTH); SBAR();
      pv_d0(o, vb0, pa0, pa1, pa2, pa3); partialSM(pB0, pB1, m_reg, mnB, alB);
      __syncthreads(); SWAIT(); SWRITE(0, SE);
      RESC(alB); __syncthreads();
      SBAR(); qkt(pA0, pA1, K_lds, qr, r32, hi);
      finishSM(pB0, pB1, alB, l_reg, pa0, pa1, pa2, pa3); SBAR();
      if (SDEPTH == 1 || j + 3 < NT) SLOAD(SE, j + 1 + SDEPTH); SBAR();
      pv_d0(o, vb0 + SHM_V, pa0, pa1, pa2, pa3); partialSM(pA0, pA1, m_reg, mnA, alA);
      __syncthreads(); SWAIT(); SWRITE(1, SO);
      RESC(alA); __syncthreads();
    }
    SBAR(); qkt(pB0, pB1, K_lds + SHM_K, qr, r32, hi);
    finishSM(pA0, pA1, alA, l_reg, pa0, pa1, pa2, pa3); SBAR();
    pv_d0(o, vb0, pa0, pa1, pa2, pa3); partialSM(pB0, pB1, m_reg, mnB, alB);
    __syncthreads(); RESC(alB);
    finishSM(pB0, pB1, alB, l_reg, pa0, pa1, pa2, pa3); SBAR();
    pv_d0(o, vb0 + SHM_V, pa0, pa1, pa2, pa3);
#undef SLOAD
#undef SWRITE
#undef SWAIT
#undef RESC
    if (hi == 0) li_l[r32] = l_reg; asm volatile("s_waitcnt lgkmcnt(0)" ::: "memory");
    float rli[16];
#pragma unroll
    for (int r = 0; r < 16; ++r) rli[r] = __builtin_amdgcn_rcpf(li_l[crow(r, hi)]);
    unsigned* pst = (unsigned*)ost;
    if (c == 0) {
#pragma unroll
      for (int d0 = 0; d0 < 4; ++d0)
#pragma unroll
        for (int rp = 0; rp < 8; ++rp) pst[(d0 * 8 + rp) * 64 + lane] = cvtpk(o[d0][2 * rp] * rli[2 * rp], o[d0][2 * rp + 1] * rli[2 * rp + 1]);
    } else {
#pragma unroll
      for (int d0 = 0; d0 < 4; ++d0)
#pragma unroll
        for (int rp = 0; rp < 8; ++rp) { const unsigned w = pst[(d0 * 8 + rp) * 64 + lane];
          o[d0][2 * rp] = __uint_as_float(w << 16) - lam * (o[d0][2 * rp] * rli[2 * rp]); o[d0][2 * rp + 1] = __uint_as_float(w & 0xffff0000u) - lam * (o[d0][2 * rp + 1] * rli[2 * rp + 1]); }
      asm volatile("s_waitcnt lgkmcnt(0)" ::: "memory");
      float* stf = (float*)ost;
      const int ch = lane & 15, rq = lane >> 4;
      f32x4 g0 = *(const f32x4*)(gsub + ch * 8), g1 = *(const f32x4*)(gsub + ch * 8 + 4); g0 = g0 * (1.f - LAM_INIT); g1 = g1 * (1.f - LAM_INIT);
#pragma unroll
      for (int rh = 0; rh < 2; ++rh) {
#pragma unroll
        for (int rr = 0; rr < 8; ++rr) { const int lr = (rr & 3) + 8 * (rr >> 2) + 4 * hi;
#pragma unroll
          for (int d0 = 0; d0 < 4; ++d0) stf[lr * 128 + d0 * 32 + r32] = o[d0][rh * 8 + rr]; }
        asm volatile("s_waitcnt lgkmcnt(0)" ::: "memory");
#pragma unroll
        for (int i = 0; i < 4; ++i) { const int row = i * 4 + rq;
          f32x4 v0 = *(const f32x4*)(stf + row * 128 + ch * 8), v1 = *(const f32x4*)(stf + row * 128 + ch * 8 + 4);
          float ss = (v0[0] * v0[0] + v0[1] * v0[1]) + (v0[2] * v0[2] + v0[3] * v0[3]) + (v1[0] * v1[0] + v1[1] * v1[1]) + (v1[2] * v1[2] + v1[3] * v1[3]);
          ss += __shfl_xor(ss, 1); ss += __shfl_xor(ss, 2); ss += __shfl_xor(ss, 4); ss += __shfl_xor(ss, 8);
          const float rs = 1.f / sqrtf(ss * (1.f / 128.f) + LN_EPS);
          v0 = v0 * rs * g0; v1 = v1 * rs * g1;
          u32x4 w; w.x = cvtpk(v0[0], v0[1]); w.y = cvtpk(v0[2], v0[3]); w.z = cvtpk(v1[0], v1[1]); w.w = cvtpk(v1[2], v1[3]);
          *(u32x4*)(AD + (qrow0 + wid * QBLK + rh * 16 + row) * LD + h * 128 + ch * 8) = w; }
        asm volatile("s_waitcnt lgkmcnt(0)" ::: "memory");
      }
    }
    __syncthreads();
  }
}
#undef KSWZ64
#undef SBAR
}
__device__ __forceinline__ void d_attn_fast(const Ctx& C, const bf16_t* __restrict__ QD, const bf16_t* __restrict__ KD, const bf16_t* __restrict__ VD, bf16_t* __restrict__ AD,
                                            const float* __restrict__ SCAL, const float* __restrict__ gsub) {
  const float lam = SCAL[0];
  const int vcu = (C.G % 8 == 0) ? (C.bx % 8) * (C.G / 8) + C.bx / 8 : C.bx;
  for (int i = 0; (long)i * C.G + vcu < 1024; ++i) {
    int bh, qb;
    if (C.G == 256) { bh = (vcu >> 5) * 8 + i * 2 + ((vcu & 31) >> 4); qb = vcu & 15; }
    else { const int L = i * C.G + vcu; bh = L >> 4; qb = L & 15; }
    fa::attn_unit(bh >> 3, bh & 7, qb, QD, KD, VD, AD, lam, gsub, (char*)C.lds);
  }
}

namespace rt {
typedef __attribute__((address_space(3))) unsigned char* lptr;
typedef short v4i16_t __attribute__((ext_vector_type(4)));
typedef unsigned u32x2 __attribute__((ext_vector_type(2)));
constexpr int RSQ = 544, RSV = 160;
constexpr int O_Q = 0, O_K = 64 * RSQ, O_ST = 2 * 64 * RSQ, O_V = 3 * 64 * RSQ, O_VP = O_V + 64 * RSV, O_P = O_VP + 64 * RSV, O_END = O_P + 64 * RSV;
constexpr int NSTEP = 68;
__device__ __forceinline__ bf16x8 ld128(lptr p) { return *(const __attribute__((address_space(3))) bf16x8*)p; }
__device__ __forceinline__ bf16x8 trfrag(lptr lo, lptr hi) {
    const v4i16_t a = __builtin_amdgcn_ds_read_tr16_b64_v4i16((__attribute__((address_space(3))) v4i16_t*)lo), b = __builtin_amdgcn_ds_read_tr16_b64_v4i16((__attribute__((address_space(3))) v4i16_t*)hi);
    return (bf16x8){a[0], a[1], a[2], a[3], b[0], b[1], b[2], b[3]}; }
__device__ __forceinline__ u32x2 pack4(const f32x4& v) { u32x2 w; w.x = cvtpk(v[0], v[1]); w.y = cvtpk(v[2], v[3]); return w; }
#define MFMA16(a, b, c) __builtin_amdgcn_mfma_f32_16x16x32_bf16((a), (b), (c), 0, 0, 0)

template <int PASS>
__device__ __forceinline__ void ret_pass(int b, int h, int vs, const bf16_t* __restrict__ QR, const bf16_t* __restrict__ KR, const bf16_t* __restrict__ VR, bf16_t* __restrict__ YR,
                                         const float lgf2, const float lgb2, const lptr lds, const int tid, const int w, const int fr, const int fq) {
    const int ct = w & 3, it0 = 2 * (w >> 2), jt = w & 3;
    const int qrow = tid >> 5, qch = tid & 31, vrow = tid >> 3, vch = tid & 7;
    const int li4 = (fr >> 2), lip = (fr & 3);
    const lptr pS = lds + O_ST + (16 * ct + fr) * RSQ + 16 * fq;
    const lptr pQ0 = lds + O_Q + (16 * it0 + fr) * RSQ + 16 * fq, pQ1 = pQ0 + 16 * RSQ;
    const lptr pK = lds + O_K + (16 * jt + fr) * RSQ + 16 * fq;
    const lptr pPw = lds + O_P + (16 * it0 + fr) * RSV + (16 * jt + 4 * fq) * 2;
    const lptr pPr = lds + O_P + (16 * it0 + fr) * RSV + (4 * fq) * 2;
    const lptr pVt = lds + O_V + (4 * fq + li4) * RSV + (16 * ct + 4 * lip) * 2;
    const lptr pKt = lds + O_K + (4 * fq + li4) * RSQ + (32 * w + 4 * lip) * 2;
    const lptr pVPt = lds + O_VP + (4 * fq + li4) * RSV + (4 * lip) * 2;
    const lptr pSTw = lds + O_ST + fr * RSQ + (32 * w + 4 * fq) * 2;
    const float lg2 = PASS ? lgb2 : lgf2, ds = __builtin_amdgcn_exp2f(lg2 * 64.f);
    const float dkv = __builtin_amdgcn_exp2f(lg2 * (PASS ? (float)vrow : (float)(63 - vrow)));
    float dq[2], msk[2][4];
#pragma unroll
    for (int t = 0; t < 2; ++t) { const int i = 16 * (it0 + t) + fr; dq[t] = __builtin_amdgcn_exp2f(lg2 * (PASS ? (float)(64 - i) : (float)(i + 1)));
#pragma unroll
        for (int r = 0; r < 4; ++r) { const int j = 16 * jt + 4 * fq + r, dd = i - j; msk[t][r] = dd > 0 ? __builtin_amdgcn_exp2f(lgf2 * (float)dd) : (dd < 0 ? __builtin_amdgcn_exp2f(lgb2 * (float)(-dd)) : 2.f); } }
    f32x4 S[2][4];
#pragma unroll
    for (int dt = 0; dt < 2; ++dt)
#pragma unroll
        for (int c4 = 0; c4 < 4; ++c4) S[dt][c4] = (f32x4){0.f, 0.f, 0.f, 0.f};
    bf16x8 stq[4], stk[4], stv;
#define RT_ROWBASE(step, rb, rq, lat) do { if ((step) < 4) { const int cc_ = PASS ? 3 - (step) : (step); rb = ML + b * CTX + cc_ * 64; rq = b * SEQ; lat = false; } \
        else { const int n_ = PASS ? (NSTEP - 1) - (step) : (step) - 4; rb = b * SEQ + n_ * 64; rq = rb; lat = true; } } while (0)
#define RT_LOAD(step) do { int rb_, rq_; bool lat_; RT_ROWBASE(step, rb_, rq_, lat_); (void)lat_; \
        _Pragma("unroll") for (int k = 0; k < 4; ++k) { stk[k] = *(const bf16x8*)(KR + (size_t)(rb_ + qrow + 16 * k) * 1024 + h * 256 + qch * 8); \
            stq[k] = *(const bf16x8*)(QR + (size_t)(rq_ + qrow + 16 * k) * 1024 + h * 256 + qch * 8); } \
        stv = *(const bf16x8*)(VR + (size_t)(rb_ + vrow) * 2048 + h * 512 + vs * 64 + vch * 8); } while (0)
#define RT_WRITE() do { \
        _Pragma("unroll") for (int k = 0; k < 4; ++k) { *(__attribute__((address_space(3))) bf16x8*)(lds + O_K + (qrow + 16 * k) * RSQ + qch * 16) = stk[k]; \
            *(__attribute__((address_space(3))) bf16x8*)(lds + O_Q + (qrow + 16 * k) * RSQ + qch * 16) = stq[k]; } \
        *(__attribute__((address_space(3))) bf16x8*)(lds + O_V + vrow * RSV + vch * 16) = stv; \
        { f32x4 a_, b_; unpack8(__builtin_bit_cast(u32x4, stv), a_, b_); a_ = a_ * dkv; b_ = b_ * dkv; const u32x4 w_ = pack8(a_, b_); \
          *(__attribute__((address_space(3))) u32x4*)(lds + O_VP + vrow * RSV + vch * 16) = w_; } } while (0)
    RT_LOAD(0); RT_WRITE();
#pragma unroll 1
    for (int step = 0; step < NSTEP; ++step) {
        int rowbase, rq_unused; bool lat; RT_ROWBASE(step, rowbase, rq_unused, lat); (void)rq_unused;
        __syncthreads();
        bf16_t* yp0 = YR + (size_t)(rowbase + 16 * it0 + fr) * 2048 + h * 512 + vs * 64 + 16 * ct + 4 * fq; bf16_t* yp1 = yp0 + (size_t)16 * 2048;
        u32x2 yo0 = {0u, 0u}, yo1 = {0u, 0u};
        if (PASS == 1 && lat) { yo0 = *(const u32x2*)yp0; yo1 = *(const u32x2*)yp1; }
        { const int nx = step + 1 < NSTEP ? step + 1 : step; RT_LOAD(nx); }
        if (lat) {
            f32x4 ay0 = {0.f, 0.f, 0.f, 0.f}, ay1 = ay0, ap0 = ay0, ap1 = ay0;
            bf16x8 as_c = ld128(pS), q0_c = ld128(pQ0), q1_c = ld128(pQ1), ak_c = q0_c;
            if (PASS == 0) ak_c = ld128(pK);
#pragma unroll
            for (int ks = 0; ks < 8; ++ks) {
                bf16x8 as_n = as_c, q0_n = q0_c, q1_n = q1_c, ak_n = ak_c;
                if (ks < 7) { as_n = ld128(pS + 64 * (ks + 1)); q0_n = ld128(pQ0 + 64 * (ks + 1)); q1_n = ld128(pQ1 + 64 * (ks + 1)); if (PASS == 0) ak_n = ld128(pK + 64 * (ks + 1)); }
                ay0 = MFMA16(as_c, q0_c, ay0); ay1 = MFMA16(as_c, q1_c, ay1);
                if (PASS == 0) { ap0 = MFMA16(ak_c, q0_c, ap0); ap1 = MFMA16(ak_c, q1_c, ap1); }
                as_c = as_n; q0_c = q0_n; q1_c = q1_n; ak_c = ak_n;
            }
            ay0 = ay0 * dq[0]; ay1 = ay1 * dq[1];
            if (PASS == 0) {
#pragma unroll
                for (int r = 0; r < 4; ++r) { ap0[r] *= msk[0][r]; ap1[r] *= msk[1][r]; }
                *(__attribute__((address_space(3))) u32x2*)(pPw) = pack4(ap0); *(__attribute__((address_space(3))) u32x2*)(pPw + 16 * RSV) = pack4(ap1);
                __syncthreads();
                const bf16x8 av0 = trfrag(pVt, pVt + 16 * RSV), av1 = trfrag(pVt + 32 * RSV, pVt + 32 * RSV + 16 * RSV);
                u32x2 pl[2][2], ph[2][2];
#pragma unroll
                for (int ks = 0; ks < 2; ++ks)
#pragma unroll
                    for (int t = 0; t < 2; ++t) { pl[ks][t] = *(const __attribute__((address_space(3))) u32x2*)(pPr + t * 16 * RSV + ks * 64); ph[ks][t] = *(const __attribute__((address_space(3))) u32x2*)(pPr + t * 16 * RSV + ks * 64 + 32); }
#pragma unroll
                for (int ks = 0; ks < 2; ++ks) { const u32x4 b0 = {pl[ks][0].x, pl[ks][0].y, ph[ks][0].x, ph[ks][0].y}, b1 = {pl[ks][1].x, pl[ks][1].y, ph[ks][1].x, ph[ks][1].y};
                    ay0 = MFMA16(ks ? av1 : av0, __builtin_bit_cast(bf16x8, b0), ay0); ay1 = MFMA16(ks ? av1 : av0, __builtin_bit_cast(bf16x8, b1), ay1); }
                *(u32x2*)yp0 = pack4(ay0); *(u32x2*)yp1 = pack4(ay1);
            } else {
                f32x4 o0, o1;
                o0[0] = __uint_as_float(yo0.x << 16); o0[1] = __uint_as_float(yo0.x & 0xffff0000u); o0[2] = __uint_as_float(yo0.y << 16); o0[3] = __uint_as_float(yo0.y & 0xffff0000u);
                o1[0] = __uint_as_float(yo1.x << 16); o1[1] = __uint_as_float(yo1.x & 0xffff0000u); o1[2] = __uint_as_float(yo1.y << 16); o1[3] = __uint_as_float(yo1.y & 0xffff0000u);
                *(u32x2*)yp0 = pack4(ay0 + o0); *(u32x2*)yp1 = pack4(ay1 + o1);
            }
        }
        bf16x8 ak[2][2], bv[2][4];
#pragma unroll
        for (int ks = 0; ks < 2; ++ks) {
#pragma unroll
            for (int dt = 0; dt < 2; ++dt) ak[ks][dt] = trfrag(pKt + dt * 32 + ks * 32 * RSQ, pKt + dt * 32 + ks * 32 * RSQ + 16 * RSQ);
#pragma unroll
            for (int c4 = 0; c4 < 4; ++c4) bv[ks][c4] = trfrag(pVPt + c4 * 32 + ks * 32 * RSV, pVPt + c4 * 32 + ks * 32 * RSV + 16 * RSV);
        }
#pragma unroll
        for (int dt = 0; dt < 2; ++dt)
#pragma unroll
            for (int c4 = 0; c4 < 4; ++c4) S[dt][c4] = S[dt][c4] * ds;
#pragma unroll
        for (int ks = 0; ks < 2; ++ks)
#pragma unroll
            for (int dt = 0; dt < 2; ++dt)
#pragma unroll
                for (int c4 = 0; c4 < 4; ++c4) S[dt][c4] = MFMA16(ak[ks][dt], bv[ks][c4], S[dt][c4]);
        __syncthreads();
#pragma unroll
        for (int dt = 0; dt < 2; ++dt)
#pragma unroll
            for (int c4 = 0; c4 < 4; ++c4) *(__attribute__((address_space(3))) u32x2*)(pSTw + c4 * 16 * RSQ + dt * 32) = pack4(S[dt][c4]);
        RT_WRITE();
    }
    __syncthreads();
#undef RT_ROWBASE
#undef RT_LOAD
#undef RT_WRITE
}
__device__ __forceinline__ void ret_stream(int b, int h, int vs, const bf16_t* __restrict__ QR, const bf16_t* __restrict__ KR, const bf16_t* __restrict__ VR, bf16_t* __restrict__ YR,
                                           const float* __restrict__ SCAL, unsigned char* lds_) {
    int tid_ = threadIdx.x; asm volatile("" : "+v"(tid_));
    const int tid = tid_, w = __builtin_amdgcn_readfirstlane(tid >> 6), lane = tid & 63, fr = lane & 15, fq = lane >> 4;
    const float L2E = 1.4426950408889634f, lgf2 = SCAL[1 + h] * L2E, lgb2 = SCAL[5 + h] * L2E;
    ret_pass<0>(b, h, vs, QR, KR, VR, YR, lgf2, lgb2, (lptr)lds_, tid, w, fr, fq);
    ret_pass<1>(b, h, vs, QR, KR, VR, YR, lgf2, lgb2, (lptr)lds_, tid, w, fr, fq);
}
#undef MFMA16
}
__device__ __forceinline__ void d_ret_fast(const Ctx& C, const bf16_t* __restrict__ QR, const bf16_t* __restrict__ KR, const bf16_t* __restrict__ VR, bf16_t* __restrict__ YR, const float* __restrict__ SCAL) {
    for (int sid0 = C.bx; sid0 < 256; sid0 += C.G) {
        const int sid = (C.G == 256) ? ((sid0 & 7) * 32 + (sid0 >> 3)) : sid0;
        rt::ret_stream(sid >> 5, (sid >> 3) & 3, sid & 7, QR, KR, VR, YR, SCAL, C.lds);
    }
}


typedef __attribute__((address_space(1))) unsigned gu32;
#define RLX_AGENT __ATOMIC_RELAXED, __HIP_MEMORY_SCOPE_AGENT
#define XB_TMO      128
#define XB_XCNT(j)  (256  + 64 * (j))
#define XB_XSUB(j)  (1280 + 64 * (j))
#define XB_XGEN(j)  (2304 + 64 * (j))
#define XB_TOP      3328
#define XB_TOPGEN   3392
#define XCD_BAR_WORDS 3456
#define XB_SPIN_CAP (1u << 18)

__device__ __forceinline__ unsigned xb_ld(unsigned* p)              { return __hip_atomic_load(p, __ATOMIC_RELAXED, __HIP_MEMORY_SCOPE_AGENT); }
__device__ __forceinline__ unsigned xb_add(unsigned* p, unsigned v) { return __hip_atomic_fetch_add(p, v, __ATOMIC_RELAXED, __HIP_MEMORY_SCOPE_AGENT); }
__device__ __forceinline__ unsigned xb_xcc_id() { return (unsigned)__builtin_amdgcn_s_getreg((3 << 11) | 20) & 0xFu; }
#define XB_SPIN(cond, bar) do { unsigned _sp = 0; while (cond) { __builtin_amdgcn_s_sleep(1); \
    if ((++_sp & 255u) == 0u) { if (xb_ld(&(bar)[XB_TMO])) break; if (_sp > XB_SPIN_CAP) { atomicAdd(&(bar)[XB_TMO], 1u); break; } } } } while (0)

struct XcdBarrier {
    unsigned* bar; unsigned x;
    volatile LAS unsigned* st;
};

__device__ __forceinline__ XcdBarrier xcd_barrier_post(unsigned* bar, volatile LAS unsigned* st) {
    XcdBarrier b; b.bar = bar; b.x = xb_xcc_id(); b.st = st;
    if (threadIdx.x == 0) (void)xb_add(&bar[XB_XCNT(b.x)], 1u);
    return b;
}
__device__ __forceinline__ void xcd_barrier_complete(unsigned* bar, unsigned x, unsigned& nloc, unsigned& nx) {
    const unsigned G = gridDim.x * gridDim.y * gridDim.z;
    unsigned sum, cnt, mine, sp = 0u;
    for (;;) {
        sum = 0u; cnt = 0u; mine = 0u;
#pragma unroll
        for (unsigned j = 0; j < 16; ++j) { const unsigned c = xb_ld(&bar[XB_XCNT(j)]); sum += c; cnt += (c > 0u) ? 1u : 0u; mine = (j == x) ? c : mine; }
        if (sum == G) break;
        __builtin_amdgcn_s_sleep(1);
        if ((++sp & 255u) == 0u) { if (xb_ld(&bar[XB_TMO])) break; if (sp > XB_SPIN_CAP) { atomicAdd(&bar[XB_TMO], 1u); break; } }
    }
    nloc = mine > 0u ? mine : 1u; nx = cnt > 0u ? cnt : 1u;
}

__device__ __forceinline__ void xcd_barrier(const XcdBarrier& b) {
    asm volatile("s_waitcnt vmcnt(0)" ::: "memory");
    __syncthreads();
    if (threadIdx.x == 0) {
        unsigned* bar = b.bar;
        __builtin_amdgcn_s_waitcnt(0);
        unsigned nloc = b.st[0], nx = b.st[1];
        if (nloc == 0u) { xcd_barrier_complete(bar, b.x, nloc, nx); b.st[0] = nloc; b.st[1] = nx; }
        const unsigned old = xb_add(&bar[XB_XSUB(b.x)], 1u);
        const unsigned gen = old / nloc;
        if (old + 1u == (gen + 1u) * nloc) {
            __builtin_amdgcn_fence(__ATOMIC_RELEASE, "agent");
            asm volatile("s_waitcnt vmcnt(0)" ::: "memory");
            const unsigned og = xb_add(&bar[XB_TOP], 1u);
            const unsigned tg = og / nx;
            if (og + 1u == (tg + 1u) * nx) xb_add(&bar[XB_TOPGEN], 1u);
            else XB_SPIN(xb_ld(&bar[XB_TOPGEN]) == tg, bar);
            __builtin_amdgcn_fence(__ATOMIC_ACQUIRE, "agent");
            xb_add(&bar[XB_XGEN(b.x)], 1u);
            asm volatile("s_waitcnt vmcnt(0)" ::: "memory");
        } else {
            XB_SPIN(xb_ld(&bar[XB_XGEN(b.x)]) == gen, bar);
            __builtin_amdgcn_fence(__ATOMIC_ACQUIRE, "agent");
            asm volatile("s_waitcnt vmcnt(0)" ::: "memory");
        }
    }
    __syncthreads();
}


__device__ __forceinline__ float gelu1(float v) {
    const float av = fabsf(v), t = __builtin_amdgcn_rcpf(av * 0.2316418882f + 1.0f);
    float q = t * 0.5307027145f + (-0.7265760135f); q = q * t + 0.7107068705f; q = q * t + (-0.142248368f); q = q * t + 0.127414796f; q = q * t;
    const float e = __builtin_amdgcn_exp2f((v * v) * (-0.72134752044f)), m = v * (q * e);
    return v < 0.f ? m : v - m; }
__device__ __forceinline__ f32x4 gelu4(const f32x4& u) { f32x4 r;
#pragma unroll
    for (int i = 0; i < 4; ++i) r[i] = gelu1(u[i]);
    return r; }
__device__ __forceinline__ void d_convgate_v(const Ctx& C, const bf16_t* __restrict__ U, const float* __restrict__ cw, const float* __restrict__ cb, bf16_t* H) {
    constexpr int NFG = DFF / 8, RB = 8, NIT = NFG * (ML / RB);
    for (int it = C.gt; it < NIT; it += C.NGT) {
        const int fg = it % NFG, rb = it / NFG, f = fg * 8, r0 = rb * RB;
        const f32x4 w0a = *(const f32x4*)(cw + f), w0b = *(const f32x4*)(cw + f + 4), w1a = *(const f32x4*)(cw + DFF + f), w1b = *(const f32x4*)(cw + DFF + f + 4);
        const f32x4 w2a = *(const f32x4*)(cw + 2 * DFF + f), w2b = *(const f32x4*)(cw + 2 * DFF + f + 4), ba = *(const f32x4*)(cb + f), bb = *(const f32x4*)(cb + f + 4);
        const int t0 = r0 & (SEQ - 1);
        f32x4 pa = {0.f, 0.f, 0.f, 0.f}, pb = pa, ca, cbv, na, nb;
        if (t0 > 0) unpack8(*(const u32x4*)(U + (size_t)(r0 - 1) * DFF + f), pa, pb);
        unpack8(*(const u32x4*)(U + (size_t)r0 * DFF + f), ca, cbv);
#pragma unroll
        for (int r = 0; r < RB; ++r) { const int row = r0 + r, t = t0 + r;
            if (t < SEQ - 1) unpack8(*(const u32x4*)(U + (size_t)(row + 1) * DFF + f), na, nb); else { na = (f32x4){0.f, 0.f, 0.f, 0.f}; nb = na; }
            f32x4 ga, gb; unpack8(*(const u32x4*)(H + (size_t)row * DFF + f), ga, gb);
            const f32x4 ua = ba + w0a * pa + w1a * ca + w2a * na, ub = bb + w0b * pb + w1b * cbv + w2b * nb;
            *(u32x4*)(H + (size_t)row * DFF + f) = pack8(gelu4(ua) * ga, gelu4(ub) * gb);
            pa = ca; pb = cbv; ca = na; cbv = nb; }
    }
}

#ifndef PROBE_DUP
#define PROBE_DUP -1
#endif
#define REP(k) for (int rep_ = 0; rep_ < ((PROBE_DUP == (k)) ? 2 : 1); ++rep_)
constexpr int LDS_BYTES = 147456;
constexpr int LDS_MISC = 147456 - 64;
struct Params { const float* in[24]; float* out; unsigned char* ws; };
__global__ void __launch_bounds__(512, 2) mega(Params P) {
    extern __shared__ __attribute__((aligned(16))) unsigned char lds[];
    cg::grid_group grid = cg::this_grid();
    { volatile LAS unsigned* m_ = (volatile LAS unsigned*)((LAS unsigned char*)lds + LDS_MISC); if (threadIdx.x < 16) m_[threadIdx.x] = 0u; }
    __syncthreads();
    XcdBarrier bar = xcd_barrier_post((unsigned*)(P.ws + WS_BAR), (volatile LAS unsigned*)((LAS unsigned char*)lds + LDS_MISC));
#define GSYNC() xcd_barrier(bar)
#define CTX() Ctx C; { int t_ = threadIdx.x; asm volatile("" : "+v"(t_)); C.tid = t_; C.lane = C.tid & 63; C.wave = C.tid >> 6; C.bx = blockIdx.x; C.G = gridDim.x; \
    C.gw = C.bx * 8 + C.wave; C.NGW = C.G * 8; C.gt = C.bx * 512 + C.tid; C.NGT = C.G * 512; C.lds = lds; }
    const float* x = P.in[0]; const float* c = P.in[1]; const float* ctx = P.in[2]; const float* cctx = P.in[3];
    const float* lng = P.in[4]; const float* lnb = P.in[5]; const float* wmod = P.in[6]; const float* bmod = P.in[7];
    const float* win = P.in[8]; const float* bgate = P.in[9]; const float* logit = P.in[10]; const float* dlam = P.in[11];
    const float* gsub = P.in[12]; const float* wret = P.in[13]; const float* wdif = P.in[14]; const float* wo = P.in[15];
    const float* ln1g = P.in[16]; const float* ln1b = P.in[17]; const float* wup = P.in[18]; const float* cw = P.in[19];
    const float* cb = P.in[20]; const float* wdn = P.in[21]; const float* ln2g = P.in[22]; const float* ln2b = P.in[23];
    unsigned char* ws = P.ws; float* out = P.out;
    float* MOD = (float*)(ws + WS_MOD); float* TAB = (float*)(ws + WS_TAB); float* SCAL = (float*)(ws + WS_SCAL); float* STATS = (float*)(ws + WS_STATS); float* RS = (float*)(ws + WS_RS);
    bf16_t* WIN = (bf16_t*)(ws + WS_WIN); bf16_t* WRET = (bf16_t*)(ws + WS_WRET); bf16_t* WDIF = (bf16_t*)(ws + WS_WDIF); bf16_t* WO = (bf16_t*)(ws + WS_WO);
    bf16_t* WUP = (bf16_t*)(ws + WS_WUP); bf16_t* WDN = (bf16_t*)(ws + WS_WDN); bf16_t* XM = (bf16_t*)(ws + WS_XM);
    bf16_t* QR = (bf16_t*)(ws + WS_QR); bf16_t* KR = (bf16_t*)(ws + WS_KR); bf16_t* VR = (bf16_t*)(ws + WS_VR); float* SST = (float*)(ws + WS_SST);
    bf16_t* QD = (bf16_t*)(ws + WS_QD); bf16_t* KD = (bf16_t*)(ws + WS_KD); bf16_t* VD = (bf16_t*)(ws + WS_VD); bf16_t* OD = (bf16_t*)(ws + WS_OD); bf16_t* AD = (bf16_t*)(ws + WS_AD);
    bf16_t* SG = (bf16_t*)(ws + WS_SG); float* MR = (float*)(ws + WS_MR); bf16_t* MB = (bf16_t*)(ws + WS_MB);
    bf16_t* UB = (bf16_t*)(ws + WS_U); bf16_t* H = (bf16_t*)(ws + WS_H);
    bf16_t* YR = (bf16_t*)out;

    {
        CTX();
        float* scr = (float*)(lds + 65536) + C.wave * (64 * 33);
        constexpr int I_IN = 16 * 352, I_RET = 32 * 32, I_DIF = 16 * 32, I_O = 16 * 32, I_UP = 16 * 176, I_DN = 44 * 32;
        constexpr int NIT = I_IN + I_RET + I_DIF + I_O + I_UP + I_DN;
        for (int it = C.gw; it < NIT; it += C.NGW) {
            int r = it;
            if (r < I_IN) { transpose_item<1>(win, 1024, NIN, WIN, scr, r, C.lane); continue; } r -= I_IN;
            if (r < I_RET) { transpose_item<0>(wret, 2048, 1024, WRET, scr, r, C.lane); continue; } r -= I_RET;
            if (r < I_DIF) { transpose_item<0>(wdif, 1024, 1024, WDIF, scr, r, C.lane); continue; } r -= I_DIF;
            if (r < I_O) { transpose_item<0>(wo, 1024, 1024, WO, scr, r, C.lane); continue; } r -= I_O;
            if (r < I_UP) { transpose_item<2>(wup, 1024, 5632, WUP, scr, r, C.lane); continue; } r -= I_UP;
            transpose_item<0>(wdn, 2816, 1024, WDN, scr, r, C.lane);
        }
        d_mod(C, c, cctx, wmod, bmod, MOD);
        d_tables(C, logit, dlam, TAB, SCAL);
    }
    grid.sync();
    REP(1) { CTX(); d_lnmod(C, x, ctx, lng, lnb, MOD, XM, STATS); }
    GSYNC();
    REP(2) fast_gemm(lds, XM, WIN + (size_t)C_QR * 1024, MA, 4096, 1024, FEpiRetQKV{QR, KR, VR, TAB});
    GSYNC();
    REP(3) { CTX(); d_ret_fast(C, QR, KR, VR, YR, SCAL); }
    GSYNC();
    REP(11) { CTX(); d_ret_stats(C, YR, RS); }
    REP(4) fast_gemm(lds, XM, WIN + (size_t)C_QD * 1024, MA, 3072, 1024, FEpiDifQKV{QD, KD, VD, TAB});
    GSYNC();
    REP(5) { CTX(); d_attn_fast(C, QD, KD, VD, AD, SCAL, gsub); }
    GSYNC();
    fast_gemm(lds, XM, WIN + (size_t)C_GR * 1024, ML, 2048, 1024, FEpiGr{YR, RS});
    GSYNC();
    REP(6) fast_gemm(lds, XM, WIN + (size_t)C_GATE * 1024, ML, 2048, 1024, FEpiGate{SG, bgate});
    GSYNC();
    REP(7) fast_gemm(lds, YR, WRET, ML, 1024, 2048, FEpiMr{MR, SG});
    GSYNC();
    REP(8) fast_gemm(lds, AD, WDIF, ML, 1024, 1024, FEpiMb{MB, MR, SG});
    GSYNC();
    fast_gemm(lds, MB, WO, ML, 1024, 1024, FEpiZ1{out, x, STATS, lng, lnb, MOD});
    GSYNC();
    { CTX(); d_ln_rows(C, out, ln1g, ln1b, MOD, XM); }
    GSYNC();
    REP(9) fast_gemm(lds, XM, WUP, ML, 5632, 1024, FEpiUG{UB, H});
    GSYNC();
    { CTX(); d_convgate_v(C, UB, cw, cb, H); }
    GSYNC();
    fast_gemm(lds, H, WDN, ML, 1024, DFF, FEpiZ2{out, MOD});
    GSYNC();
    { CTX(); d_ln_rows(C, out, ln2g, ln2b, MOD, (bf16_t*)nullptr); }
}

extern "C" void kernel_launch(void* const* d_in, const int* in_sizes, int n_in, void* d_out, int out_size, void* d_ws, size_t ws_size, hipStream_t stream) {
    static int grid = 0;
    if (grid == 0) {
        if (n_in != 24 || ws_size < WS_NEED) { fprintf(stderr, "kernel_launch: unexpected n_in %d / ws %zu\n", n_in, ws_size); grid = -1; return; }
        int dev = 0, cus = 0, per_cu = 0;
        if (hipGetDevice(&dev) != hipSuccess || hipDeviceGetAttribute(&cus, hipDeviceAttributeMultiprocessorCount, dev) != hipSuccess) { grid = -1; return; }
        if (hipFuncSetAttribute((const void*)mega, hipFuncAttributeMaxDynamicSharedMemorySize, LDS_BYTES) != hipSuccess) { fprintf(stderr, "kernel_launch: hipFuncSetAttribute failed\n"); grid = -1; return; }
        if (hipOccupancyMaxActiveBlocksPerMultiprocessor(&per_cu, (const void*)mega, 512, LDS_BYTES) != hipSuccess || per_cu < 1) { fprintf(stderr, "kernel_launch: occupancy query failed (%d)\n", per_cu); (void)hipGetLastError(); grid = -1; return; }
        grid = cus * 1;
        fprintf(stderr, "kernel_launch: cus %d per_cu %d grid %d\n", cus, per_cu, grid);
    }
    if (grid < 0) return;
    if (hipMemsetAsync((char*)d_ws + WS_BAR, 0, 16384, stream) != hipSuccess) { fprintf(stderr, "kernel_launch: memset failed\n"); return; }
    Params p{};
    for (int i = 0; i < 24; ++i) p.in[i] = (const float*)d_in[i];
    p.out = (float*)d_out; p.ws = (unsigned char*)d_ws;
    void* args[] = {&p};
    hipError_t e = hipLaunchCooperativeKernel((const void*)mega, dim3(grid), dim3(512), args, LDS_BYTES, stream);
    if (e != hipSuccess) fprintf(stderr, "kernel_launch: cooperative launch failed: %s (grid %d)\n", hipGetErrorString(e), grid);
}
```

Measured before the change: 3.781 ms.

## Fuse depthwise conv+GELU gate into up-GEMM epilogue, remap blocks by XCD, double-buffer retention loads

The up-projection GEMM epilogue now applies the 3-tap depthwise conv, GELU and gate directly in registers. Neighbour rows come from DPP lane shifts and an LDS exchange across waves. Only tile-edge rows go to a small side buffer, and a light fix-up pass finishes them, replacing the full U/G round trip and the separate conv pass. Block-to-work mapping now uses a runtime XCD-aware virtual CU index, computed from per-XCD atomic counters, for the GEMM schedule, retention and attention. The retention stream loop is unrolled by two with ping-pong register staging so loads run two steps ahead. The trade-offs are more epilogue register pressure, extra barriers inside the GEMM epilogue, and a fallback to blockIdx when the XCD distribution is uneven.

```diff
diff --git a/kernel.hip b/kernel.hip
--- a/kernel.hip
+++ b/kernel.hip
@@ -43,9 +43,10 @@
 constexpr size_t WS_SG = WS_R;
 constexpr size_t WS_MR = WS_R + 128 * MiB;
 constexpr size_t WS_MB = WS_R + 256 * MiB;
-constexpr size_t WS_U = WS_R;
+constexpr size_t WS_SIDE = WS_R;
 constexpr size_t WS_H = WS_R + 176 * MiB;
 constexpr size_t WS_NEED = 512 * MiB;
+constexpr int LDS_MISC = 147456 - 64;
 
 __device__ __forceinline__ float bf2f(bf16_t v) { return __uint_as_float(((unsigned)v) << 16); }
 __device__ __forceinline__ bf16_t f2bf(float f) { unsigned u = __float_as_uint(f); return (bf16_t)((u + 0x7fffu + ((u >> 16) & 1u)) >> 16); }
@@ -78,7 +79,7 @@
 }
 
 
-struct Ctx { int tid, lane, wave, bx, G, gw, NGW, gt, NGT; unsigned char* lds; };
+struct Ctx { int tid, lane, wave, bx, G, gw, NGW, gt, NGT, vcu; unsigned char* lds; };
 
 __device__ __forceinline__ void d_mod(const Ctx& C, const float* __restrict__ c, const float* __restrict__ cctx, const float* __restrict__ wmod,
                                       const float* __restrict__ bmod, float* __restrict__ MOD) {
@@ -564,6 +565,15 @@
 }
 
 
+__device__ __forceinline__ float gelu1(float v) {
+    const float av = fabsf(v), t = __builtin_amdgcn_rcpf(av * 0.2316418882f + 1.0f);
+    float q = t * 0.5307027145f + (-0.7265760135f); q = q * t + 0.7107068705f; q = q * t + (-0.142248368f); q = q * t + 0.127414796f; q = q * t;
+    const float e = __builtin_amdgcn_exp2f((v * v) * (-0.72134752044f)), m = v * (q * e);
+    return v < 0.f ? m : v - m; }
+__device__ __forceinline__ f32x4 gelu4(const f32x4& u) { f32x4 r;
+#pragma unroll
+    for (int i = 0; i < 4; ++i) r[i] = gelu1(u[i]);
+    return r; }
 typedef unsigned u32x4 __attribute__((ext_vector_type(4)));
 typedef float f32x2_t __attribute__((ext_vector_type(2))); typedef __bf16 bf16x2_t __attribute__((ext_vector_type(2)));
 __device__ __forceinline__ unsigned cvtpk(float lo, float hi) { f32x2_t v = {lo, hi}; bf16x2_t b = __builtin_convertvector(v, bf16x2_t); return __builtin_bit_cast(unsigned, b); }
@@ -714,6 +724,70 @@
 #pragma unroll
         EPI_ROWS { const size_t o = (size_t)(row0 + ai * 128 + m * 16) * DFF + c0; *(u32x4*)(U + o) = pack8(acc[ai][0][m][0], acc[ai][0][m][1]); *(u32x4*)(G + o) = pack8(acc[ai][1][m][0], acc[ai][1][m][1]); }
     } };
+template <int CTRL> __device__ __forceinline__ float dpp_mov(float oldv, float srcv) {
+    return __int_as_float(__builtin_amdgcn_update_dpp(__float_as_int(oldv), __float_as_int(srcv), CTRL, 0xF, 0xF, false)); }
+constexpr int DPP_SHL1 = 0x101, DPP_SHR1 = 0x111, DPP_ROR1 = 0x121, DPP_ROR15 = 0x12F;
+constexpr int LDS_XCH = 131072;
+struct FEpiUGC { static constexpr bool PERM = true, AFTER_DRAIN = false; bf16_t* H; bf16_t* SIDE; const float* cw; const float* cb; unsigned char* lds;
+    __device__ __forceinline__ void operator()(AccT acc, const pg8::Unit& u, int wr, int wc, int fr, int fq) const {
+        LAS float* X = (LAS float*)((LAS unsigned char*)lds + LDS_XCH);
+        const int w8 = wr * 4 + wc;
+#pragma unroll
+        for (int ai = 0; ai < 2; ++ai)
+#pragma unroll
+            for (int n = 0; n < 2; ++n) {
+                if (fr == 0) *(LAS f32x4*)(X + ((w8 * 2 + ai) * 2 + 0) * 32 + 8 * fq + 4 * n) = acc[ai][0][0][n];
+                if (fr == 15) *(LAS f32x4*)(X + ((w8 * 2 + ai) * 2 + 1) * 32 + 8 * fq + 4 * n) = acc[ai][0][3][n]; }
+        asm volatile("s_waitcnt lgkmcnt(0)\n\ts_barrier" ::: "memory");
+        const int f = u.pn * 128 + wc * 32 + 8 * fq, row0 = u.pm * 256 + wr * 64 + fr, ws8 = (wr ^ 1) * 4 + wc;
+        f32x4 w0[2], w1[2], w2[2], bb[2];
+#pragma unroll
+        for (int n = 0; n < 2; ++n) { w0[n] = *(const f32x4*)(cw + f + 4 * n); w1[n] = *(const f32x4*)(cw + DFF + f + 4 * n); w2[n] = *(const f32x4*)(cw + 2 * DFF + f + 4 * n); bb[n] = *(const f32x4*)(cb + f + 4 * n); }
+#pragma unroll
+        for (int ai = 0; ai < 2; ++ai) {
+            const int aiu = wr ? ai : ai - 1, aid = wr ? ai + 1 : ai;
+            f32x4 eu[2], ed[2];
+#pragma unroll
+            for (int n = 0; n < 2; ++n) { eu[n] = (f32x4){0.f, 0.f, 0.f, 0.f}; ed[n] = eu[n];
+                if (aiu >= 0) eu[n] = *(const LAS f32x4*)(X + ((ws8 * 2 + aiu) * 2 + 1) * 32 + 8 * fq + 4 * n);
+                if (aid <= 1) ed[n] = *(const LAS f32x4*)(X + ((ws8 * 2 + aid) * 2 + 0) * 32 + 8 * fq + 4 * n); }
+#pragma unroll
+            for (int m = 0; m < 4; ++m) {
+                const int r = ai * 128 + wr * 64 + m * 16 + fr;
+                f32x4 hv[2];
+#pragma unroll
+                for (int n = 0; n < 2; ++n) {
+                    const f32x4 cur = acc[ai][0][m][n]; f32x4 up, dn;
+#pragma unroll
+                    for (int e = 0; e < 4; ++e) {
+                        const float ou = (m > 0) ? dpp_mov<DPP_ROR1>(0.f, acc[ai][0][m > 0 ? m - 1 : 0][n][e]) : eu[n][e];
+                        up[e] = dpp_mov<DPP_SHR1>(ou, cur[e]);
+                        const float od = (m < 3) ? dpp_mov<DPP_ROR15>(0.f, acc[ai][0][m < 3 ? m + 1 : 3][n][e]) : ed[n][e];
+                        dn[e] = dpp_mov<DPP_SHL1>(od, cur[e]); }
+                    const f32x4 uc = bb[n] + w0[n] * up + w1[n] * cur + w2[n] * dn;
+                    hv[n] = gelu4(uc) * acc[ai][1][m][n]; }
+                if (r != 0 && r != 255) *(u32x4*)(H + (size_t)(row0 + ai * 128 + m * 16) * DFF + f) = pack8(hv[0], hv[1]);
+                if ((ai == 0 && m == 0 && wr == 0 && fr < 2) || (ai == 1 && m == 3 && wr == 1 && fr >= 14)) {
+                    const int k = (r < 2) ? r : r - 252;
+                    *(u32x4*)(SIDE + ((size_t)u.pm * 6 + k) * DFF + f) = pack8(acc[ai][0][m][0], acc[ai][0][m][1]);
+                    if (r == 0 || r == 255) *(u32x4*)(SIDE + ((size_t)u.pm * 6 + (r == 0 ? 4 : 5)) * DFF + f) = pack8(acc[ai][1][m][0], acc[ai][1][m][1]); }
+            }
+        }
+    } };
+__device__ __forceinline__ void d_conv_fix(const Ctx& C, const bf16_t* __restrict__ SIDE, const float* __restrict__ cw, const float* __restrict__ cb, bf16_t* __restrict__ H) {
+    constexpr int NFG = DFF / 8;
+    for (int it = C.gt; it < (ML / 256) * 2 * NFG; it += C.NGT) {
+        const int fg = it % NFG, pe = it / NFG, pm = pe >> 1, edge = pe & 1, f = fg * 8, row = pm * 256 + (edge ? 255 : 0), t = row & (SEQ - 1);
+        f32x4 ua = {0.f, 0.f, 0.f, 0.f}, ub = ua, ca, cb2, da = ua, db = ua, ga, gb;
+        const bf16_t* S0 = SIDE + (size_t)pm * 6 * DFF + f;
+        if (!edge) { if (t != 0) unpack8(*(const u32x4*)(S0 - 6 * DFF + 3 * DFF), ua, ub); unpack8(*(const u32x4*)(S0), ca, cb2); unpack8(*(const u32x4*)(S0 + DFF), da, db); unpack8(*(const u32x4*)(S0 + 4 * DFF), ga, gb); }
+        else { unpack8(*(const u32x4*)(S0 + 2 * DFF), ua, ub); unpack8(*(const u32x4*)(S0 + 3 * DFF), ca, cb2); if (t != SEQ - 1) unpack8(*(const u32x4*)(S0 + 6 * DFF), da, db); unpack8(*(const u32x4*)(S0 + 5 * DFF), ga, gb); }
+        const f32x4 w0a = *(const f32x4*)(cw + f), w0b = *(const f32x4*)(cw + f + 4), w1a = *(const f32x4*)(cw + DFF + f), w1b = *(const f32x4*)(cw + DFF + f + 4);
+        const f32x4 w2a = *(const f32x4*)(cw + 2 * DFF + f), w2b = *(const f32x4*)(cw + 2 * DFF + f + 4), ba = *(const f32x4*)(cb + f), bb = *(const f32x4*)(cb + f + 4);
+        const f32x4 x0 = ba + w0a * ua + w1a * ca + w2a * da, x1 = bb + w0b * ub + w1b * cb2 + w2b * db;
+        *(u32x4*)(H + (size_t)row * DFF + f) = pack8(gelu4(x0) * ga, gelu4(x1) * gb);
+    }
+}
 struct FEpiZ2 { static constexpr bool PERM = true, AFTER_DRAIN = false; float* Z; const float* MOD;
     __device__ __forceinline__ void operator()(AccT acc, const pg8::Unit& u, int wr, int wc, int fr, int fq) const {
         const int row0 = u.pm * 256 + wr * 64 + fr, c0 = u.pn * 256 + wc * 32 + 8 * fq;
@@ -726,7 +800,7 @@
                 EPI_ROWS { float* zp = Z + (size_t)(row0 + ai * 128 + m * 16) * 1024 + c; *(f32x4*)zp = *(const f32x4*)zp * ALPHA + gm * acc[ai][bj][m][n]; } }
     } };
 template <class Epi> __device__ __forceinline__ void fast_gemm(unsigned char* lds, const bf16_t* A, const bf16_t* Bt, int M, int N, int K, const Epi& E) {
-    pg8::Gemm g{A, Bt, M, N, K}; pg8::StaticOrder S; S.init(M, N, (int)gridDim.x, (int)blockIdx.x);
+    pg8::Gemm g{A, Bt, M, N, K}; pg8::StaticOrder S; S.init(M, N, (int)gridDim.x, (int)((volatile LAS unsigned*)((LAS unsigned char*)lds + LDS_MISC))[7]);
     pg8::gemm_phase<Epi, pg8::StaticOrder, true, true>((PG8_LAS unsigned char*)lds, g, S, E);
     __syncthreads();
 }
@@ -917,7 +991,7 @@
 __device__ __forceinline__ void d_attn_fast(const Ctx& C, const bf16_t* __restrict__ QD, const bf16_t* __restrict__ KD, const bf16_t* __restrict__ VD, bf16_t* __restrict__ AD,
                                             const float* __restrict__ SCAL, const float* __restrict__ gsub) {
   const float lam = SCAL[0];
-  const int vcu = (C.G % 8 == 0) ? (C.bx % 8) * (C.G / 8) + C.bx / 8 : C.bx;
+  const int vcu = (C.G == 256) ? C.vcu : C.bx;
   for (int i = 0; (long)i * C.G + vcu < 1024; ++i) {
     int bh, qb;
     if (C.G == 256) { bh = (vcu >> 5) * 8 + i * 2 + ((vcu & 31) >> 4); qb = vcu & 15; }
@@ -967,92 +1041,94 @@
     for (int dt = 0; dt < 2; ++dt)
 #pragma unroll
         for (int c4 = 0; c4 < 4; ++c4) S[dt][c4] = (f32x4){0.f, 0.f, 0.f, 0.f};
-    bf16x8 stq[4], stk[4], stv;
+    struct StageRegs { bf16x8 q[4], k[4], v; } sA, sB;
 #define RT_ROWBASE(step, rb, rq, lat) do { if ((step) < 4) { const int cc_ = PASS ? 3 - (step) : (step); rb = ML + b * CTX + cc_ * 64; rq = b * SEQ; lat = false; } \
         else { const int n_ = PASS ? (NSTEP - 1) - (step) : (step) - 4; rb = b * SEQ + n_ * 64; rq = rb; lat = true; } } while (0)
-#define RT_LOAD(step) do { int rb_, rq_; bool lat_; RT_ROWBASE(step, rb_, rq_, lat_); (void)lat_; \
-        _Pragma("unroll") for (int k = 0; k < 4; ++k) { stk[k] = *(const bf16x8*)(KR + (size_t)(rb_ + qrow + 16 * k) * 1024 + h * 256 + qch * 8); \
-            stq[k] = *(const bf16x8*)(QR + (size_t)(rq_ + qrow + 16 * k) * 1024 + h * 256 + qch * 8); } \
-        stv = *(const bf16x8*)(VR + (size_t)(rb_ + vrow) * 2048 + h * 512 + vs * 64 + vch * 8); } while (0)
-#define RT_WRITE() do { \
-        _Pragma("unroll") for (int k = 0; k < 4; ++k) { *(__attribute__((address_space(3))) bf16x8*)(lds + O_K + (qrow + 16 * k) * RSQ + qch * 16) = stk[k]; \
-            *(__attribute__((address_space(3))) bf16x8*)(lds + O_Q + (qrow + 16 * k) * RSQ + qch * 16) = stq[k]; } \
-        *(__attribute__((address_space(3))) bf16x8*)(lds + O_V + vrow * RSV + vch * 16) = stv; \
-        { f32x4 a_, b_; unpack8(__builtin_bit_cast(u32x4, stv), a_, b_); a_ = a_ * dkv; b_ = b_ * dkv; const u32x4 w_ = pack8(a_, b_); \
+#define RT_LOAD(R, step_) do { const int st_ = (step_) < NSTEP ? (step_) : NSTEP - 1; int rb_, rq_; bool lat_; RT_ROWBASE(st_, rb_, rq_, lat_); (void)lat_; \
+        _Pragma("unroll") for (int k = 0; k < 4; ++k) { R.k[k] = *(const bf16x8*)(KR + (size_t)(rb_ + qrow + 16 * k) * 1024 + h * 256 + qch * 8); \
+            R.q[k] = *(const bf16x8*)(QR + (size_t)(rq_ + qrow + 16 * k) * 1024 + h * 256 + qch * 8); } \
+        R.v = *(const bf16x8*)(VR + (size_t)(rb_ + vrow) * 2048 + h * 512 + vs * 64 + vch * 8); } while (0)
+#define RT_WRITE(R) do { \
+        _Pragma("unroll") for (int k = 0; k < 4; ++k) { *(__attribute__((address_space(3))) bf16x8*)(lds + O_K + (qrow + 16 * k) * RSQ + qch * 16) = R.k[k]; \
+            *(__attribute__((address_space(3))) bf16x8*)(lds + O_Q + (qrow + 16 * k) * RSQ + qch * 16) = R.q[k]; } \
+        *(__attribute__((address_space(3))) bf16x8*)(lds + O_V + vrow * RSV + vch * 16) = R.v; \
+        { f32x4 a_, b_; unpack8(__builtin_bit_cast(u32x4, R.v), a_, b_); a_ = a_ * dkv; b_ = b_ * dkv; const u32x4 w_ = pack8(a_, b_); \
           *(__attribute__((address_space(3))) u32x4*)(lds + O_VP + vrow * RSV + vch * 16) = w_; } } while (0)
-    RT_LOAD(0); RT_WRITE();
+    RT_LOAD(sA, 0); RT_WRITE(sA); RT_LOAD(sB, 1);
+#define RT_STEP(step, RL, RW) do { \
+        int rowbase, rq_unused; bool lat; RT_ROWBASE(step, rowbase, rq_unused, lat); (void)rq_unused; \
+        __syncthreads(); \
+        bf16_t* yp0 = YR + (size_t)(rowbase + 16 * it0 + fr) * 2048 + h * 512 + vs * 64 + 16 * ct + 4 * fq; bf16_t* yp1 = yp0 + (size_t)16 * 2048; \
+        u32x2 yo0 = {0u, 0u}, yo1 = {0u, 0u}; \
+        if (PASS == 1 && lat) { yo0 = *(const u32x2*)yp0; yo1 = *(const u32x2*)yp1; } \
+        RT_LOAD(RL, (step) + 2);                                    \
+        if (lat) { \
+            f32x4 ay0 = {0.f, 0.f, 0.f, 0.f}, ay1 = ay0, ap0 = ay0, ap1 = ay0; \
+            bf16x8 as_c = ld128(pS), q0_c = ld128(pQ0), q1_c = ld128(pQ1), ak_c = q0_c; \
+            if (PASS == 0) ak_c = ld128(pK); \
+_Pragma("unroll") \
+            for (int ks = 0; ks < 8; ++ks) { \
+                bf16x8 as_n = as_c, q0_n = q0_c, q1_n = q1_c, ak_n = ak_c; \
+                if (ks < 7) { as_n = ld128(pS + 64 * (ks + 1)); q0_n = ld128(pQ0 + 64 * (ks + 1)); q1_n = ld128(pQ1 + 64 * (ks + 1)); if (PASS == 0) ak_n = ld128(pK + 64 * (ks + 1)); } \
+                ay0 = MFMA16(as_c, q0_c, ay0); ay1 = MFMA16(as_c, q1_c, ay1); \
+                if (PASS == 0) { ap0 = MFMA16(ak_c, q0_c, ap0); ap1 = MFMA16(ak_c, q1_c, ap1); } \
+                as_c = as_n; q0_c = q0_n; q1_c = q1_n; ak_c = ak_n; \
+            } \
+            ay0 = ay0 * dq[0]; ay1 = ay1 * dq[1]; \
+            if (PASS == 0) { \
+_Pragma("unroll") \
+                for (int r = 0; r < 4; ++r) { ap0[r] *= msk[0][r]; ap1[r] *= msk[1][r]; } \
+                *(__attribute__((address_space(3))) u32x2*)(pPw) = pack4(ap0); *(__attribute__((address_space(3))) u32x2*)(pPw + 16 * RSV) = pack4(ap1); \
+                __syncthreads(); \
+                const bf16x8 av0 = trfrag(pVt, pVt + 16 * RSV), av1 = trfrag(pVt + 32 * RSV, pVt + 32 * RSV + 16 * RSV); \
+                u32x2 pl[2][2], ph[2][2]; \
+_Pragma("unroll") \
+                for (int ks = 0; ks < 2; ++ks) \
+_Pragma("unroll") \
+                    for (int t = 0; t < 2; ++t) { pl[ks][t] = *(const __attribute__((address_space(3))) u32x2*)(pPr + t * 16 * RSV + ks * 64); ph[ks][t] = *(const __attribute__((address_space(3))) u32x2*)(pPr + t * 16 * RSV + ks * 64 + 32); } \
+_Pragma("unroll") \
+                for (int ks = 0; ks < 2; ++ks) { const u32x4 b0 = {pl[ks][0].x, pl[ks][0].y, ph[ks][0].x, ph[ks][0].y}, b1 = {pl[ks][1].x, pl[ks][1].y, ph[ks][1].x, ph[ks][1].y}; \
+                    ay0 = MFMA16(ks ? av1 : av0, __builtin_bit_cast(bf16x8, b0), ay0); ay1 = MFMA16(ks ? av1 : av0, __builtin_bit_cast(bf16x8, b1), ay1); } \
+                *(u32x2*)yp0 = pack4(ay0); *(u32x2*)yp1 = pack4(ay1); \
+            } else { \
+                f32x4 o0, o1; \
+                o0[0] = __uint_as_float(yo0.x << 16); o0[1] = __uint_as_float(yo0.x & 0xffff0000u); o0[2] = __uint_as_float(yo0.y << 16); o0[3] = __uint_as_float(yo0.y & 0xffff0000u); \
+                o1[0] = __uint_as_float(yo1.x << 16); o1[1] = __uint_as_float(yo1.x & 0xffff0000u); o1[2] = __uint_as_float(yo1.y << 16); o1[3] = __uint_as_float(yo1.y & 0xffff0000u); \
+                *(u32x2*)yp0 = pack4(ay0 + o0); *(u32x2*)yp1 = pack4(ay1 + o1); \
+            } \
+        } \
+        bf16x8 ak[2][2], bv[2][4]; \
+_Pragma("unroll") \
+        for (int ks = 0; ks < 2; ++ks) { \
+_Pragma("unroll") \
+            for (int dt = 0; dt < 2; ++dt) ak[ks][dt] = trfrag(pKt + dt * 32 + ks * 32 * RSQ, pKt + dt * 32 + ks * 32 * RSQ + 16 * RSQ); \
+_Pragma("unroll") \
+            for (int c4 = 0; c4 < 4; ++c4) bv[ks][c4] = trfrag(pVPt + c4 * 32 + ks * 32 * RSV, pVPt + c4 * 32 + ks * 32 * RSV + 16 * RSV); \
+        } \
+_Pragma("unroll") \
+        for (int dt = 0; dt < 2; ++dt) \
+_Pragma("unroll") \
+            for (int c4 = 0; c4 < 4; ++c4) S[dt][c4] = S[dt][c4] * ds; \
+_Pragma("unroll") \
+        for (int ks = 0; ks < 2; ++ks) \
+_Pragma("unroll") \
+            for (int dt = 0; dt < 2; ++dt) \
+_Pragma("unroll") \
+                for (int c4 = 0; c4 < 4; ++c4) S[dt][c4] = MFMA16(ak[ks][dt], bv[ks][c4], S[dt][c4]); \
+        __syncthreads(); \
+_Pragma("unroll") \
+        for (int dt = 0; dt < 2; ++dt) \
+_Pragma("unroll") \
+            for (int c4 = 0; c4 < 4; ++c4) *(__attribute__((address_space(3))) u32x2*)(pSTw + c4 * 16 * RSQ + dt * 32) = pack4(S[dt][c4]); \
+        RT_WRITE(RW); \
+    } while (0)
 #pragma unroll 1
-    for (int step = 0; step < NSTEP; ++step) {
-        int rowbase, rq_unused; bool lat; RT_ROWBASE(step, rowbase, rq_unused, lat); (void)rq_unused;
-        __syncthreads();
-        bf16_t* yp0 = YR + (size_t)(rowbase + 16 * it0 + fr) * 2048 + h * 512 + vs * 64 + 16 * ct + 4 * fq; bf16_t* yp1 = yp0 + (size_t)16 * 2048;
-        u32x2 yo0 = {0u, 0u}, yo1 = {0u, 0u};
-        if (PASS == 1 && lat) { yo0 = *(const u32x2*)yp0; yo1 = *(const u32x2*)yp1; }
-        { const int nx = step + 1 < NSTEP ? step + 1 : step; RT_LOAD(nx); }
-        if (lat) {
-            f32x4 ay0 = {0.f, 0.f, 0.f, 0.f}, ay1 = ay0, ap0 = ay0, ap1 = ay0;
-            bf16x8 as_c = ld128(pS), q0_c = ld128(pQ0), q1_c = ld128(pQ1), ak_c = q0_c;
-            if (PASS == 0) ak_c = ld128(pK);
-#pragma unroll
-            for (int ks = 0; ks < 8; ++ks) {
-                bf16x8 as_n = as_c, q0_n = q0_c, q1_n = q1_c, ak_n = ak_c;
-                if (ks < 7) { as_n = ld128(pS + 64 * (ks + 1)); q0_n = ld128(pQ0 + 64 * (ks + 1)); q1_n = ld128(pQ1 + 64 * (ks + 1)); if (PASS == 0) ak_n = ld128(pK + 64 * (ks + 1)); }
-                ay0 = MFMA16(as_c, q0_c, ay0); ay1 = MFMA16(as_c, q1_c, ay1);
-                if (PASS == 0) { ap0 = MFMA16(ak_c, q0_c, ap0); ap1 = MFMA16(ak_c, q1_c, ap1); }
-                as_c = as_n; q0_c = q0_n; q1_c = q1_n; ak_c = ak_n;
-            }
-            ay0 = ay0 * dq[0]; ay1 = ay1 * dq[1];
-            if (PASS == 0) {
-#pragma unroll
-                for (int r = 0; r < 4; ++r) { ap0[r] *= msk[0][r]; ap1[r] *= msk[1][r]; }
-                *(__attribute__((address_space(3))) u32x2*)(pPw) = pack4(ap0); *(__attribute__((address_space(3))) u32x2*)(pPw + 16 * RSV) = pack4(ap1);
-                __syncthreads();
-                const bf16x8 av0 = trfrag(pVt, pVt + 16 * RSV), av1 = trfrag(pVt + 32 * RSV, pVt + 32 * RSV + 16 * RSV);
-                u32x2 pl[2][2], ph[2][2];
-#pragma unroll
-                for (int ks = 0; ks < 2; ++ks)
-#pragma unroll
-                    for (int t = 0; t < 2; ++t) { pl[ks][t] = *(const __attribute__((address_space(3))) u32x2*)(pPr + t * 16 * RSV + ks * 64); ph[ks][t] = *(const __attribute__((address_space(3))) u32x2*)(pPr + t * 16 * RSV + ks * 64 + 32); }
-#pragma unroll
-                for (int ks = 0; ks < 2; ++ks) { const u32x4 b0 = {pl[ks][0].x, pl[ks][0].y, ph[ks][0].x, ph[ks][0].y}, b1 = {pl[ks][1].x, pl[ks][1].y, ph[ks][1].x, ph[ks][1].y};
-                    ay0 = MFMA16(ks ? av1 : av0, __builtin_bit_cast(bf16x8, b0), ay0); ay1 = MFMA16(ks ? av1 : av0, __builtin_bit_cast(bf16x8, b1), ay1); }
-                *(u32x2*)yp0 = pack4(ay0); *(u32x2*)yp1 = pack4(ay1);
-            } else {
-                f32x4 o0, o1;
-                o0[0] = __uint_as_float(yo0.x << 16); o0[1] = __uint_as_float(yo0.x & 0xffff0000u); o0[2] = __uint_as_float(yo0.y << 16); o0[3] = __uint_as_float(yo0.y & 0xffff0000u);
-                o1[0] = __uint_as_float(yo1.x << 16); o1[1] = __uint_as_float(yo1.x & 0xffff0000u); o1[2] = __uint_as_float(yo1.y << 16); o1[3] = __uint_as_float(yo1.y & 0xffff0000u);
-                *(u32x2*)yp0 = pack4(ay0 + o0); *(u32x2*)yp1 = pack4(ay1 + o1);
-            }
-        }
-        bf16x8 ak[2][2], bv[2][4];
-#pragma unroll
-        for (int ks = 0; ks < 2; ++ks) {
-#pragma unroll
-            for (int dt = 0; dt < 2; ++dt) ak[ks][dt] = trfrag(pKt + dt * 32 + ks * 32 * RSQ, pKt + dt * 32 + ks * 32 * RSQ + 16 * RSQ);
-#pragma unroll
-            for (int c4 = 0; c4 < 4; ++c4) bv[ks][c4] = trfrag(pVPt + c4 * 32 + ks * 32 * RSV, pVPt + c4 * 32 + ks * 32 * RSV + 16 * RSV);
-        }
-#pragma unroll
-        for (int dt = 0; dt < 2; ++dt)
-#pragma unroll
-            for (int c4 = 0; c4 < 4; ++c4) S[dt][c4] = S[dt][c4] * ds;
-#pragma unroll
-        for (int ks = 0; ks < 2; ++ks)
-#pragma unroll
-            for (int dt = 0; dt < 2; ++dt)
-#pragma unroll
-                for (int c4 = 0; c4 < 4; ++c4) S[dt][c4] = MFMA16(ak[ks][dt], bv[ks][c4], S[dt][c4]);
-        __syncthreads();
-#pragma unroll
-        for (int dt = 0; dt < 2; ++dt)
-#pragma unroll
-            for (int c4 = 0; c4 < 4; ++c4) *(__attribute__((address_space(3))) u32x2*)(pSTw + c4 * 16 * RSQ + dt * 32) = pack4(S[dt][c4]);
-        RT_WRITE();
-    }
+    for (int step2 = 0; step2 < NSTEP; step2 += 2) { RT_STEP(step2, sA, sB); RT_STEP(step2 + 1, sB, sA); }
     __syncthreads();
 #undef RT_ROWBASE
 #undef RT_LOAD
 #undef RT_WRITE
+#undef RT_STEP
 }
 __device__ __forceinline__ void ret_stream(int b, int h, int vs, const bf16_t* __restrict__ QR, const bf16_t* __restrict__ KR, const bf16_t* __restrict__ VR, bf16_t* __restrict__ YR,
                                            const float* __restrict__ SCAL, unsigned char* lds_) {
@@ -1066,7 +1142,7 @@
 }
 __device__ __forceinline__ void d_ret_fast(const Ctx& C, const bf16_t* __restrict__ QR, const bf16_t* __restrict__ KR, const bf16_t* __restrict__ VR, bf16_t* __restrict__ YR, const float* __restrict__ SCAL) {
     for (int sid0 = C.bx; sid0 < 256; sid0 += C.G) {
-        const int sid = (C.G == 256) ? ((sid0 & 7) * 32 + (sid0 >> 3)) : sid0;
+        const int sid = (C.G == 256) ? C.vcu : sid0;
         rt::ret_stream(sid >> 5, (sid >> 3) & 3, sid & 7, QR, KR, VR, YR, SCAL, C.lds);
     }
 }
@@ -1143,15 +1219,6 @@
 }
 
 
-__device__ __forceinline__ float gelu1(float v) {
-    const float av = fabsf(v), t = __builtin_amdgcn_rcpf(av * 0.2316418882f + 1.0f);
-    float q = t * 0.5307027145f + (-0.7265760135f); q = q * t + 0.7107068705f; q = q * t + (-0.142248368f); q = q * t + 0.127414796f; q = q * t;
-    const float e = __builtin_amdgcn_exp2f((v * v) * (-0.72134752044f)), m = v * (q * e);
-    return v < 0.f ? m : v - m; }
-__device__ __forceinline__ f32x4 gelu4(const f32x4& u) { f32x4 r;
-#pragma unroll
-    for (int i = 0; i < 4; ++i) r[i] = gelu1(u[i]);
-    return r; }
 __device__ __forceinline__ void d_convgate_v(const Ctx& C, const bf16_t* __restrict__ U, const float* __restrict__ cw, const float* __restrict__ cb, bf16_t* H) {
     constexpr int NFG = DFF / 8, RB = 8, NIT = NFG * (ML / RB);
     for (int it = C.gt; it < NIT; it += C.NGT) {
@@ -1177,7 +1244,6 @@
 #endif
 #define REP(k) for (int rep_ = 0; rep_ < ((PROBE_DUP == (k)) ? 2 : 1); ++rep_)
 constexpr int LDS_BYTES = 147456;
-constexpr int LDS_MISC = 147456 - 64;
 struct Params { const float* in[24]; float* out; unsigned char* ws; };
 __global__ void __launch_bounds__(512, 2) mega(Params P) {
     extern __shared__ __attribute__((aligned(16))) unsigned char lds[];
@@ -1186,8 +1252,10 @@
     __syncthreads();
     XcdBarrier bar = xcd_barrier_post((unsigned*)(P.ws + WS_BAR), (volatile LAS unsigned*)((LAS unsigned char*)lds + LDS_MISC));
 #define GSYNC() xcd_barrier(bar)
+    volatile LAS unsigned* misc_ = (volatile LAS unsigned*)((LAS unsigned char*)lds + LDS_MISC);
+    if (threadIdx.x == 0) { unsigned* xq = (unsigned*)(P.ws + WS_BAR) + 3584; misc_[4] = bar.x; misc_[5] = atomicAdd(&xq[bar.x * 8], 1u); }
 #define CTX() Ctx C; { int t_ = threadIdx.x; asm volatile("" : "+v"(t_)); C.tid = t_; C.lane = C.tid & 63; C.wave = C.tid >> 6; C.bx = blockIdx.x; C.G = gridDim.x; \
-    C.gw = C.bx * 8 + C.wave; C.NGW = C.G * 8; C.gt = C.bx * 512 + C.tid; C.NGT = C.G * 512; C.lds = lds; }
+    C.gw = C.bx * 8 + C.wave; C.NGW = C.G * 8; C.gt = C.bx * 512 + C.tid; C.NGT = C.G * 512; C.lds = lds; C.vcu = (int)misc_[6]; }
     const float* x = P.in[0]; const float* c = P.in[1]; const float* ctx = P.in[2]; const float* cctx = P.in[3];
     const float* lng = P.in[4]; const float* lnb = P.in[5]; const float* wmod = P.in[6]; const float* bmod = P.in[7];
     const float* win = P.in[8]; const float* bgate = P.in[9]; const float* logit = P.in[10]; const float* dlam = P.in[11];
@@ -1201,7 +1269,7 @@
     bf16_t* QR = (bf16_t*)(ws + WS_QR); bf16_t* KR = (bf16_t*)(ws + WS_KR); bf16_t* VR = (bf16_t*)(ws + WS_VR); float* SST = (float*)(ws + WS_SST);
     bf16_t* QD = (bf16_t*)(ws + WS_QD); bf16_t* KD = (bf16_t*)(ws + WS_KD); bf16_t* VD = (bf16_t*)(ws + WS_VD); bf16_t* OD = (bf16_t*)(ws + WS_OD); bf16_t* AD = (bf16_t*)(ws + WS_AD);
     bf16_t* SG = (bf16_t*)(ws + WS_SG); float* MR = (float*)(ws + WS_MR); bf16_t* MB = (bf16_t*)(ws + WS_MB);
-    bf16_t* UB = (bf16_t*)(ws + WS_U); bf16_t* H = (bf16_t*)(ws + WS_H);
+    bf16_t* SIDE = (bf16_t*)(ws + WS_SIDE); bf16_t* H = (bf16_t*)(ws + WS_H);
     bf16_t* YR = (bf16_t*)out;
 
     {
@@ -1222,6 +1290,11 @@
         d_tables(C, logit, dlam, TAB, SCAL);
     }
     grid.sync();
+    if (threadIdx.x == 0) { const unsigned* xq = (const unsigned*)(P.ws + WS_BAR) + 3584; unsigned pre = 0u; bool even = true;
+        for (unsigned j = 0; j < 16; ++j) { const unsigned c_ = __hip_atomic_load(&xq[j * 8], __ATOMIC_RELAXED, __HIP_MEMORY_SCOPE_AGENT); if (j < misc_[4]) pre += c_; if (j < 8 ? c_ != gridDim.x / 8 : c_ != 0u) even = false; }
+        misc_[6] = pre + misc_[5];
+        misc_[7] = even ? (misc_[5] * 8u + misc_[4]) : blockIdx.x; }
+    __syncthreads();
     REP(1) { CTX(); d_lnmod(C, x, ctx, lng, lnb, MOD, XM, STATS); }
     GSYNC();
     REP(2) fast_gemm(lds, XM, WIN + (size_t)C_QR * 1024, MA, 4096, 1024, FEpiRetQKV{QR, KR, VR, TAB});
@@ -1245,9 +1318,9 @@
     GSYNC();
     { CTX(); d_ln_rows(C, out, ln1g, ln1b, MOD, XM); }
     GSYNC();
-    REP(9) fast_gemm(lds, XM, WUP, ML, 5632, 1024, FEpiUG{UB, H});
+    REP(9) fast_gemm(lds, XM, WUP, ML, 5632, 1024, FEpiUGC{H, SIDE, cw, cb, lds});
     GSYNC();
-    { CTX(); d_convgate_v(C, UB, cw, cb, H); }
+    { CTX(); d_conv_fix(C, SIDE, cw, cb, H); }
     GSYNC();
     fast_gemm(lds, H, WDN, ML, 1024, DFF, FEpiZ2{out, MOD});
     GSYNC();
```

Result: no change. 3.741 ms (-1.0%).
